# Kernel tuning notes

Hardware: AMD Instinct MI355X
Metric: run time of the kernel (lower is better)

The kernel has to match this reference:

```python
"""Hybrid diffusion / flow-matching backbone layer (parallel head groups, Hymba style).

Inputs:  x (BATCH, SEQ, D_MODEL) noisy latent tokens on a grid of width GRID_W,
         c (BATCH, D_MODEL) timestep + pooled condition vector,
         ctx (BATCH, CTX_LEN, D_MODEL) context tokens (un-noised prefix, no positions),
         c_ctx (D_MODEL,) learned modulation vector for context tokens, plus all weights.
Output:  (BATCH, SEQ, D_MODEL) latent stream after DEPTH layers and a final RMSNorm.

Per layer (same weights for context and latent tokens):
  macaron half-step SwiGLU FFN -> token mixing [GQA head group | bidirectional mLSTM head group]
  -> macaron half-step SwiGLU FFN, every sub-layer pre-RMSNorm + adaLN (shift, scale, gate).
"""
import jax, jax.numpy as jnp
from jax import lax


D_MODEL = 2048
BATCH = 8
SEQ = 2048
DEPTH = 1

GRID_W = 64
CTX_LEN = 256
HEAD_DIM = 128
MIX_WIDTH = D_MODEL
ATT_HEADS = MIX_WIDTH // 2 // HEAD_DIM
KV_HEADS = ATT_HEADS // 4
GROUP = ATT_HEADS // KV_HEADS
M_HEADS = (MIX_WIDTH - ATT_HEADS * HEAD_DIM) // HEAD_DIM
ATT_Q_W = ATT_HEADS * HEAD_DIM
KV_W = KV_HEADS * HEAD_DIM
M_W = M_HEADS * HEAD_DIM
N_GATES = 4 * M_HEADS
PROJ_WIDTH = ATT_Q_W + 2 * KV_W + 4 * M_W + N_GATES
SPLIT_POINTS = (ATT_Q_W, ATT_Q_W + KV_W, ATT_Q_W + 2 * KV_W, ATT_Q_W + 2 * KV_W + 2 * M_W,
                ATT_Q_W + 2 * KV_W + 3 * M_W, ATT_Q_W + 2 * KV_W + 4 * M_W)
AXIS_DIM = HEAD_DIM // 2
ROPE_THETA = 10000.0
Q_BLOCK = 128
MLSTM_CHUNK = 64
CONV_K = 5
D_FF = 256 * ((8 * D_MODEL // 3 + 255) // 256)
N_MOD = 9
RMS_EPS = 1e-6


def rms_norm(x, g):
    xf = x.astype(jnp.float32)
    y = xf * lax.rsqrt(jnp.mean(xf * xf, axis=-1, keepdims=True) + RMS_EPS)
    return (y * g.astype(jnp.float32)).astype(x.dtype)


def adaln(x, g, mod, i):
    return rms_norm(x, g) * (1 + mod[:, i + 1, None, :]) + mod[:, i, None, :]


def half_step_ffn(x, mod, i, g, w_up, w_down):
    h = adaln(x, g, mod, i)
    a, b = jnp.split(h @ w_up, 2, axis=-1)
    return x + 0.5 * mod[:, i + 2, None, :] * ((jax.nn.silu(a) * b) @ w_down)


def axial_rope_tables(rows):
    row = jnp.repeat(jnp.arange(rows), GRID_W).astype(jnp.float32)
    col = jnp.tile(jnp.arange(GRID_W), rows).astype(jnp.float32)
    inv = jnp.power(ROPE_THETA, -jnp.arange(0, AXIS_DIM, 2, dtype=jnp.float32) / AXIS_DIM)
    ang_r = row[:, None] * inv[None, :]
    ang_c = col[:, None] * inv[None, :]
    return (jnp.cos(ang_r), jnp.sin(ang_r), jnp.cos(ang_c), jnp.sin(ang_c))


def rotate_half(x, cos, sin):
    x1, x2 = jnp.split(x, 2, axis=-1)
    c, s = cos[:, None, :], sin[:, None, :]
    return jnp.concatenate([x1 * c - x2 * s, x2 * c + x1 * s], axis=-1)


def apply_axial_rope(x, rope):
    cr, sr, cc, sc = rope
    xr, xcol = jnp.split(x.astype(jnp.float32), 2, axis=-1)
    return jnp.concatenate([rotate_half(xr, cr, sr), rotate_half(xcol, cc, sc)], axis=-1).astype(x.dtype)


def short_conv(x, w, b):
    y = lax.conv_general_dilated(x, w[:, None, :].astype(x.dtype), window_strides=(1,),
                                 padding=[(CONV_K // 2, CONV_K // 2)],
                                 dimension_numbers=('NWC', 'WIO', 'NWC'),
                                 feature_group_count=x.shape[-1])
    return y + b


def mixer_projections(h, w_in, q_gain, k_gain, conv_w, conv_b, gate_b, rope):
    B, T, _ = h.shape
    aq, ak, av, mqk, mv, mo, gt = jnp.split(h @ w_in, SPLIT_POINTS, axis=-1)
    aq = rms_norm(aq.reshape(B, T, ATT_HEADS, HEAD_DIM), q_gain)
    ak = rms_norm(ak.reshape(B, T, KV_HEADS, HEAD_DIM), k_gain)
    if rope is not None:
        aq = apply_axial_rope(aq, rope)
        ak = apply_axial_rope(ak, rope)
    av = av.reshape(B, T, KV_HEADS, HEAD_DIM)
    mq, mk = jnp.split(jax.nn.silu(short_conv(mqk, conv_w, conv_b)), 2, axis=-1)
    mq = mq.reshape(B, T, M_HEADS, HEAD_DIM)
    mk = mk.reshape(B, T, M_HEADS, HEAD_DIM) * HEAD_DIM ** -0.5
    mv = mv.reshape(B, T, M_HEADS, HEAD_DIM)
    mo = jax.nn.sigmoid(mo)
    gt = (gt.astype(jnp.float32) + gate_b.astype(jnp.float32)).reshape(B, T, 4, M_HEADS)
    ig_f = gt[:, :, 0]
    lf_f = jax.nn.log_sigmoid(gt[:, :, 1])
    ig_b = gt[:, :, 2]
    lf_b = jax.nn.log_sigmoid(gt[:, :, 3])
    return (aq, ak, av), (mq, mk, mv, mo, ig_f, lf_f, ig_b, lf_b)


def attend(q, k, v):
    s = jnp.einsum('bqhgd,bkhd->bhgqk', q, k, preferred_element_type=jnp.float32) * HEAD_DIM ** -0.5
    p = jax.nn.softmax(s, axis=-1).astype(v.dtype)
    return jnp.einsum('bhgqk,bkhd->bqhgd', p, v)


def latent_attention(q, k_all, v_all):
    B, T = q.shape[:2]
    qb = q.reshape(B, T // Q_BLOCK, Q_BLOCK, KV_HEADS, GROUP, HEAD_DIM).swapaxes(0, 1)
    out = lax.map(lambda blk: attend(blk, k_all, v_all), qb)
    return out.swapaxes(0, 1).reshape(B, T, ATT_Q_W)


def mlstm_chunk(carry, inp):
    C0, n0, m0 = carry
    q, k, v, ig, lf = inp
    L = q.shape[2]
    b = jnp.cumsum(lf, axis=-1)
    lower = jnp.tril(jnp.ones((L, L), dtype=bool))
    d_log = jnp.where(lower, b[..., :, None] - b[..., None, :] + ig[..., None, :], -jnp.inf)
    inter = b + m0[..., None]
    m = jnp.maximum(inter, jnp.max(d_log, axis=-1))
    s = jnp.einsum('bhld,bhsd->bhls', q, k) * jnp.exp(d_log - m[..., None])
    a = jnp.exp(inter - m)
    num = jnp.einsum('bhls,bhsd->bhld', s, v) + a[..., None] * jnp.einsum('bhld,bhde->bhle', q, C0)
    den = jnp.abs(jnp.sum(s, axis=-1) + a * jnp.einsum('bhld,bhd->bhl', q, n0))
    h = num / jnp.maximum(den, jnp.exp(-m))[..., None]
    g = b[..., -1:] - b + ig
    total = b[..., -1] + m0
    m_new = jnp.maximum(total, jnp.max(g, axis=-1))
    wg = jnp.exp(g - m_new[..., None])
    decay = jnp.exp(total - m_new)
    C_new = decay[..., None, None] * C0 + jnp.einsum('bhs,bhsd,bhse->bhde', wg, k, v)
    n_new = decay[..., None] * n0 + jnp.einsum('bhs,bhsd->bhd', wg, k)
    return (C_new, n_new, m_new), h


def mlstm_scan(q, k, v, ig, lf, state):
    B, T, H, d = q.shape
    nc = T // MLSTM_CHUNK

    def chunks(a):
        a = a.astype(jnp.float32).reshape((B, nc, MLSTM_CHUNK) + a.shape[2:])
        return jnp.moveaxis(jnp.moveaxis(a, 3, 2), 1, 0)

    state, h = lax.scan(mlstm_chunk, state, (chunks(q), chunks(k), chunks(v), chunks(ig), chunks(lf)))
    h = jnp.moveaxis(jnp.moveaxis(h, 0, 1), 2, 3).reshape(B, T, H, d)
    return h, state


def mlstm_bidir(q, k, v, ig_f, lf_f, ig_b, lf_b, s_f, s_b):
    h_f, s_f = mlstm_scan(q, k, v, ig_f, lf_f, s_f)
    flip = lambda a: jnp.flip(a, axis=1)
    h_b, s_b = mlstm_scan(flip(q), flip(k), flip(v), flip(ig_b), flip(lf_b), s_b)
    return (h_f + flip(h_b)).astype(q.dtype), s_f, s_b


def mixer_output(att, hm, mo, m_gain, w_out):
    B, T = att.shape[:2]
    hm = rms_norm(hm, m_gain.reshape(M_HEADS, HEAD_DIM)) * mo.reshape(B, T, M_HEADS, HEAD_DIM)
    return jnp.concatenate([att.reshape(B, T, ATT_Q_W), hm.reshape(B, T, M_W)], axis=-1) @ w_out


def setup_inputs(seed: int = 0) -> dict:
    key = jax.random.key(seed)
    ks = jax.random.split(key, 20)
    D = D_MODEL
    nrm = lambda k, shape, scale: jax.random.normal(k, shape, jnp.float32) * scale
    f_bias = jnp.linspace(3.0, 6.0, M_HEADS, dtype=jnp.float32)
    gate_sel = jnp.array([0.0, 1.0, 0.0, 1.0], jnp.float32)
    gate_b = (nrm(ks[16], (DEPTH, 4, M_HEADS), 0.1)
              + gate_sel[None, :, None] * f_bias[None, None, :]).reshape(DEPTH, N_GATES)
    return {
        'x': nrm(ks[0], (BATCH, SEQ, D), 1.0),
        'c': nrm(ks[1], (BATCH, D), 1.0),
        'ctx': nrm(ks[2], (BATCH, CTX_LEN, D), 1.0),
        'c_ctx': nrm(ks[3], (D,), 1.0),
        'w_mod': nrm(ks[4], (DEPTH, D, N_MOD * D), 0.5 * D ** -0.5),
        'b_mod': nrm(ks[5], (DEPTH, N_MOD * D), 0.02),
        'g_norm': 1.0 + nrm(ks[6], (DEPTH, 3, D), 0.02),
        'w_ffn1_up': nrm(ks[7], (DEPTH, D, 2 * D_FF), D ** -0.5),
        'w_ffn1_down': nrm(ks[8], (DEPTH, D_FF, D), D_FF ** -0.5),
        'w_ffn2_up': nrm(ks[9], (DEPTH, D, 2 * D_FF), D ** -0.5),
        'w_ffn2_down': nrm(ks[10], (DEPTH, D_FF, D), D_FF ** -0.5),
        'w_in': nrm(ks[11], (DEPTH, D, PROJ_WIDTH), D ** -0.5),
        'q_gain': 1.0 + nrm(ks[12], (DEPTH, HEAD_DIM), 0.02),
        'k_gain': 1.0 + nrm(ks[13], (DEPTH, HEAD_DIM), 0.02),
        'conv_w': nrm(ks[14], (DEPTH, CONV_K, 2 * M_W), CONV_K ** -0.5),
        'conv_b': nrm(ks[15], (DEPTH, 2 * M_W), 0.02),
        'gate_b': gate_b,
        'm_gain': 1.0 + nrm(ks[17], (DEPTH, M_W), 0.02),
        'w_out': nrm(ks[18], (DEPTH, MIX_WIDTH, D), MIX_WIDTH ** -0.5),
        'g_final': 1.0 + nrm(ks[19], (D,), 0.02),
    }


def reference(x, c, ctx, c_ctx, w_mod, b_mod, g_norm, w_ffn1_up, w_ffn1_down, w_ffn2_up, w_ffn2_down,
              w_in, q_gain, k_gain, conv_w, conv_b, gate_b, m_gain, w_out, g_final):
    B, T, _ = x.shape
    ROWS = T // GRID_W
    rope = axial_rope_tables(ROWS)
    silu_c = jax.nn.silu(c)
    silu_cc = jax.nn.silu(c_ctx)[None, :]
    zero_state = (jnp.zeros((B, M_HEADS, HEAD_DIM, HEAD_DIM), jnp.float32),
                  jnp.zeros((B, M_HEADS, HEAD_DIM), jnp.float32),
                  jnp.zeros((B, M_HEADS), jnp.float32))
    xl, xc = x, ctx
    for l in range(DEPTH):
        mod_l = (silu_c @ w_mod[l] + b_mod[l]).reshape(B, N_MOD, D_MODEL)
        mod_c = (silu_cc @ w_mod[l] + b_mod[l]).reshape(1, N_MOD, D_MODEL)
        xl = half_step_ffn(xl, mod_l, 0, g_norm[l, 0], w_ffn1_up[l], w_ffn1_down[l])
        xc = half_step_ffn(xc, mod_c, 0, g_norm[l, 0], w_ffn1_up[l], w_ffn1_down[l])
        hl = adaln(xl, g_norm[l, 1], mod_l, 3)
        hc = adaln(xc, g_norm[l, 1], mod_c, 3)
        mix = (w_in[l], q_gain[l], k_gain[l], conv_w[l], conv_b[l], gate_b[l])
        (aq_l, ak_l, av_l), m_l = mixer_projections(hl, *mix, rope)
        (aq_c, ak_c, av_c), m_c = mixer_projections(hc, *mix, None)
        hm_c, st_f, st_b = mlstm_bidir(*m_c[:3], *m_c[4:], zero_state, zero_state)
        hm_l, _, _ = mlstm_bidir(*m_l[:3], *m_l[4:], st_f, st_b)
        att_l = latent_attention(aq_l, jnp.concatenate([ak_c, ak_l], axis=1),
                                 jnp.concatenate([av_c, av_l], axis=1))
        xl = xl + mod_l[:, 5, None, :] * mixer_output(att_l, hm_l, m_l[3], m_gain[l], w_out[l])
        xl = half_step_ffn(xl, mod_l, 6, g_norm[l, 2], w_ffn2_up[l], w_ffn2_down[l])
        if l + 1 < DEPTH:
            Bc, Tc = aq_c.shape[:2]
            att_c = attend(aq_c.reshape(Bc, Tc, KV_HEADS, GROUP, HEAD_DIM), ak_c, av_c)
            xc = xc + mod_c[:, 5, None, :] * mixer_output(att_c, hm_c, m_c[3], m_gain[l], w_out[l])
            xc = half_step_ffn(xc, mod_c, 6, g_norm[l, 2], w_ffn2_up[l], w_ffn2_down[l])
    return rms_norm(xl, g_final)
```

## Files before the change

kernel.hip:

```cpp
#include <hip/hip_runtime.h>
#include <hip/hip_cooperative_groups.h>
#include <cstdio>
#include <cstdint>
namespace cg = cooperative_groups;

#define LAS __attribute__((address_space(3)))
typedef unsigned short bf16_t;
typedef short bf16x8 __attribute__((ext_vector_type(8)));
typedef short s16x4 __attribute__((ext_vector_type(4)));
typedef float f32x4 __attribute__((ext_vector_type(4)));
typedef float f32x16 __attribute__((ext_vector_type(16)));
typedef unsigned u32x4 __attribute__((ext_vector_type(4)));
typedef unsigned u32x2 __attribute__((ext_vector_type(2)));

#ifndef PHMASK
#define PHMASK 0x1fff
#endif
#define HAS(k) ((PHMASK >> (k)) & 1)
#ifndef DUPMASK
#define DUPMASK 0
#endif
#ifndef MK_MULTI
#define MK_MULTI 0
#endif

constexpr int DM = 2048, NB = 8, TL = 2048, TCX = 256, NLAT = NB * TL, NCTX = NB * TCX, MR = NLAT + NCTX;
constexpr int DFF = 5632, NUP = 2 * DFF, PW = 5664, PWP = 5888, NMOD = 9, MODW = NMOD * DM;
constexpr int SKV = TCX + TL;
constexpr float RMS_EPS = 1e-6f;
constexpr int NPH = 13;

constexpr size_t al256(size_t x) { return (x + 255) / 256 * 256; }
constexpr size_t WS_MOD = 0;
constexpr size_t WS_CTR = WS_MOD + (size_t)9 * MODW * 4;
constexpr size_t WS_BAR = WS_CTR + 256;
constexpr size_t WS_RSS = al256(WS_BAR + 3456 * 4);
constexpr size_t WS_ROPE = WS_RSS + (size_t)NLAT * 4;
constexpr size_t WS_SW3 = al256(WS_ROPE + 4096 * 4);
constexpr size_t WS_WUP1 = WS_SW3 + (size_t)8 * NUP * 4;
constexpr size_t WS_WDN1 = WS_WUP1 + (size_t)NUP * DM * 2;
constexpr size_t WS_WIN = WS_WDN1 + (size_t)DM * DFF * 2;
constexpr size_t WS_WOUT = WS_WIN + (size_t)PWP * DM * 2;
constexpr size_t WS_WUP2 = WS_WOUT + (size_t)DM * DM * 2;
constexpr size_t WS_WDN2 = WS_WUP2 + (size_t)NUP * DM * 2;
constexpr size_t WS_H = WS_WDN2 + (size_t)DM * DFF * 2;
constexpr size_t WS_HID = WS_H + (size_t)MR * DM * 2;
constexpr size_t WS_Q = WS_HID;
constexpr size_t WS_K = WS_Q + (size_t)NLAT * 1024 * 2;
constexpr size_t WS_V = WS_K + (size_t)NB * SKV * 256 * 2;
constexpr size_t WS_MQK = WS_V + (size_t)NB * SKV * 256 * 2;
constexpr size_t WS_MV = WS_MQK + (size_t)MR * 2048 * 2;
constexpr size_t WS_MO = WS_MV + (size_t)MR * 1024 * 2;
constexpr size_t WS_GT = WS_MO + (size_t)NLAT * 1024 * 2;
constexpr size_t WS_PROJ_END = WS_GT + (size_t)MR * 32 * 4;
constexpr size_t WS_ATT = WS_HID + (size_t)MR * DFF * 2;
constexpr size_t WS_PART = WS_ATT;
constexpr size_t WS_XC = WS_ATT + (size_t)NLAT * 2048 * 2;
constexpr size_t WS_END = WS_XC + (size_t)NCTX * DM * 4;
static_assert(WS_PROJ_END <= WS_ATT, "projection outputs must fit in the hidden buffer");

constexpr int LDS_STAGE = 131072;
constexpr int LDS_RED = LDS_STAGE;
constexpr int LDS_CTL = LDS_STAGE + 8192;
constexpr int LDS_BYTES = LDS_CTL + 64;
constexpr int QS_LD = 136, JS_LD = 72;
constexpr int ML_QS = 0, ML_KS = ML_QS + 64 * QS_LD * 2, ML_KT = ML_KS + 64 * QS_LD * 2, ML_VT = ML_KT + 128 * 64 * 2, ML_PS = ML_VT + 144 * 64 * 2,
              ML_C0 = ML_PS + 64 * JS_LD * 2, ML_SC = ML_C0 + 144 * QS_LD * 2, ML_CW = ML_SC + 5 * 64 * 4, ML_CB = ML_CW + 5 * 256 * 4, ML_END = ML_CB + 256 * 4;
static_assert(ML_END <= LDS_BYTES, "mLSTM LDS");

struct Params {
    const float *x, *c, *ctx, *c_ctx, *w_mod, *b_mod, *g_norm, *w_up1, *w_dn1, *w_up2, *w_dn2, *w_in, *q_gain, *k_gain, *conv_w, *conv_b, *gate_b, *m_gain, *w_out, *g_final;
    float* out; unsigned char* ws; int ph_lo, ph_hi;
};

__device__ __forceinline__ int otid() { int t = threadIdx.x; asm volatile("" : "+v"(t)); return t; }
__device__ __forceinline__ unsigned cvt_pk_bf16(float lo, float hi) { unsigned r; asm volatile("v_cvt_pk_bf16_f32 %0, %1, %2" : "=v"(r) : "v"(lo), "v"(hi)); return r; }
__device__ __forceinline__ float bf2f(unsigned short v) { return __uint_as_float(((unsigned)v) << 16); }
__device__ __forceinline__ float silu_f(float x) { return x * __builtin_amdgcn_rcpf(1.0f + __expf(-x)); }
__device__ __forceinline__ float sigmoid_f(float x) { return __builtin_amdgcn_rcpf(1.0f + __expf(-x)); }
__device__ __forceinline__ float logsigmoid_f(float x) { return fminf(x, 0.f) - __logf(1.0f + __expf(-fabsf(x))); }

namespace pg8 {
constexpr int BM = 256, BK = 64, HALF = 128, HTB = HALF * BK * 2, NXCD = 8, WGM = 8;
__device__ __forceinline__ int lds_byte(int r, int c) { const int st = (r >> 4) * 2 + (c >> 5), rr = r & 15, cc = c & 31, ob = rr * 64 + cc * 2; return st * 1024 + (ob ^ (((ob >> 9) & 1) << 5)); }
__device__ __forceinline__ void stage_rc(int b, int& R, int& C) { const int st = b / 1024, sb = b % 1024, swz = sb ^ (((sb >> 9) & 1) << 5); R = (st >> 1) * 16 + swz / 64; C = (st & 1) * 32 + (swz % 64) / 2; }
__device__ __forceinline__ int perm32(int rho) { const int n = rho >> 4, i = rho & 15; return 8 * (i >> 2) + 4 * n + (i & 3); }
struct Unit { int pm, pn, ks; };
struct Gemm { const bf16_t* A; const bf16_t* Bt; int M, N, K, ld; };
struct StaticOrder {
    int nM, nN, nwg, G, c, pm0, nNr;
    __device__ void init(int M, int N, int G_, int c_, int pm0_ = 0, int ksplit = 1) { nM = M / BM; nNr = N / BM; nN = nNr * ksplit; nwg = nM * nN; G = G_; c = c_; pm0 = pm0_; }
    __device__ bool next(int i, Unit& u) const {
        const long L = (long)i * G + c; if (L >= nwg) return false;
        int wgid = (int)L; { const int q = nwg / NXCD, r = nwg % NXCD, xcd = wgid % NXCD, off = wgid / NXCD; wgid = (xcd < r ? xcd * (q + 1) : r * (q + 1) + (xcd - r) * q) + off; }
        const int nig = WGM * nN, gid = wgid / nig, fm = gid * WGM, gsz = (nM - fm) < WGM ? (nM - fm) : WGM;
        u.pm = pm0 + fm + ((wgid % nig) % gsz); const int pe = (wgid % nig) / gsz; u.pn = pe % nNr; u.ks = pe / nNr; return true;
    }
};

template <class Epi>
__device__ __forceinline__ void gemm_phase(LAS unsigned char* lds, const Gemm g, const StaticOrder& S, const Epi& E) {
    const int tid = otid(), wid = __builtin_amdgcn_readfirstlane(tid >> 6), lane = tid & 63, wr = wid >> 2, wc = wid & 3, fr = lane & 15, fq = lane >> 4;
    const int K = g.K, nt = K / BK;
    unsigned voffA[2], voffB[2];
#pragma unroll
    for (int i = 0; i < 2; ++i) { int R, C; stage_rc(tid * 16 + i * 8192, R, C); const int Rb = Epi::PERM ? ((R & ~31) + perm32(R & 31)) : R;
        voffA[i] = (unsigned)(R * g.ld + C) * 2u; voffB[i] = (unsigned)(Rb * g.ld + C) * 2u; }
    const size_t kstep = (size_t)(BK * 2);
    const size_t hstep = (size_t)HALF * g.ld * 2;
    const size_t ksB = (size_t)K * 2;
    const size_t tstep = 2 * hstep;
    const unsigned ldsw = (unsigned)wid * 1024u;
    const int aoff = lds_byte(wr * 64 + fr, fq * 8), boff = lds_byte(wc * 32 + fr, fq * 8);
#define PG8_SA(b, h) (((b) * 2 + (h)) * HTB)
#define PG8_SB(b, h) ((4 + (b) * 2 + (h)) * HTB)
#define PG8_STAGE(bufoff, gbase, voff) do { _Pragma("unroll") for (int _i = 0; _i < 2; ++_i) \
        __builtin_amdgcn_global_load_lds((const unsigned*)((const char*)(gbase) + (voff)[_i]), (LAS unsigned*)(lds + (bufoff) + ldsw + _i * 8192), 16, 0, 0); } while (0)
#define PG8_LDA(dst, b, h) do { _Pragma("unroll") for (int m = 0; m < 4; ++m) _Pragma("unroll") for (int k = 0; k < 2; ++k) dst[m][k] = *(const LAS bf16x8*)(lds + PG8_SA(b, h) + aoff + m * 2048 + k * 1024); } while (0)
#define PG8_LDB(dst, b, h) do { _Pragma("unroll") for (int n = 0; n < 2; ++n) _Pragma("unroll") for (int k = 0; k < 2; ++k) dst[n][k] = *(const LAS bf16x8*)(lds + PG8_SB(b, h) + boff + n * 2048 + k * 1024); } while (0)
#define PG8_MMA(ai, bj, At, Bt) do { __builtin_amdgcn_s_setprio(1); _Pragma("unroll") for (int m = 0; m < 4; ++m) _Pragma("unroll") for (int n = 0; n < 2; ++n) _Pragma("unroll") for (int k = 0; k < 2; ++k) \
        acc[ai][bj][m][n] = __builtin_amdgcn_mfma_f32_16x16x32_bf16(Bt[n][k], At[m][k], acc[ai][bj][m][n], 0, 0, 0); __builtin_amdgcn_s_setprio(0); } while (0)
#define PG8_WAIT_V(n) asm volatile("s_waitcnt vmcnt(" #n ")" ::: "memory")
#define PG8_WAIT_L(n) asm volatile("s_waitcnt lgkmcnt(" #n ")" ::: "memory")
#define PG8_BAR __builtin_amdgcn_s_barrier()
#define PG8_SCHED __builtin_amdgcn_sched_barrier(0)
    Unit cur, nxt; int ui = 0;
    if (!S.next(0, cur)) return;
    f32x4 acc[2][2][4][2];
#pragma unroll
    for (int a = 0; a < 2; ++a)
#pragma unroll
        for (int b = 0; b < 2; ++b)
#pragma unroll
            for (int m = 0; m < 4; ++m)
#pragma unroll
                for (int n = 0; n < 2; ++n) acc[a][b][m][n] = (f32x4){0.f, 0.f, 0.f, 0.f};
    bf16x8 At[4][2], B0[2][2], B1[2][2];
    typename Epi::Pre pre;
    const char* cA = (const char*)g.A + (size_t)cur.pm * tstep + cur.ks * ksB; const char* cB = (const char*)g.Bt + (size_t)cur.pn * tstep + cur.ks * ksB;
    PG8_STAGE(PG8_SB(0, 0), cB, voffB); PG8_STAGE(PG8_SA(0, 0), cA, voffA); PG8_STAGE(PG8_SB(0, 1), cB + hstep, voffB); PG8_STAGE(PG8_SA(0, 1), cA + hstep, voffA);
    if (wr == 1) PG8_BAR;
    PG8_WAIT_V(4); PG8_BAR;
    PG8_STAGE(PG8_SB(1, 0), cB + kstep, voffB); PG8_STAGE(PG8_SA(1, 0), cA + kstep, voffA); PG8_STAGE(PG8_SB(1, 1), cB + hstep + kstep, voffB);
    PG8_WAIT_V(6); PG8_BAR;
    for (;;) {
        const bool has_next = S.next(ui + 1, nxt);
        const char* nA = has_next ? (const char*)g.A + (size_t)nxt.pm * tstep + nxt.ks * ksB : cA; const char* nB = has_next ? (const char*)g.Bt + (size_t)nxt.pn * tstep + nxt.ks * ksB : cB;
        for (int t = 0; t < nt; t += 2) {
            const bool last = (t == nt - 2);
            if (last) E.prefetch(pre, cur, wr, wc, fr, fq);
            const char* a1 = cA + (size_t)(t + 1) * kstep;
            const char* a2 = last ? nA : cA + (size_t)(t + 2) * kstep; const char* b2 = last ? nB : cB + (size_t)(t + 2) * kstep;
            const char* a3 = a2 + kstep; const char* b3 = b2 + kstep;
            PG8_LDB(B0, 0, 0); PG8_SCHED; PG8_LDA(At, 0, 0); PG8_STAGE(PG8_SA(1, 1), a1 + hstep, voffA);
            PG8_WAIT_L(8); PG8_BAR; PG8_WAIT_L(0); PG8_MMA(0, 0, At, B0); PG8_BAR; PG8_SCHED;
            PG8_LDB(B1, 0, 1); PG8_STAGE(PG8_SB(0, 0), b2, voffB);
            PG8_BAR; PG8_WAIT_L(0); PG8_MMA(0, 1, At, B1); PG8_BAR;
            PG8_LDA(At, 0, 1); PG8_STAGE(PG8_SA(0, 0), a2, voffA);
            PG8_BAR; PG8_WAIT_L(0); PG8_MMA(1, 0, At, B0); PG8_BAR; PG8_SCHED;
            PG8_STAGE(PG8_SB(0, 1), b2 + hstep, voffB);
            PG8_WAIT_V(6); PG8_BAR; PG8_MMA(1, 1, At, B1); PG8_BAR;
            PG8_LDB(B0, 1, 0); PG8_SCHED; PG8_LDA(At, 1, 0); PG8_STAGE(PG8_SA(0, 1), a2 + hstep, voffA);
            PG8_WAIT_L(8); PG8_BAR; PG8_WAIT_L(0); PG8_MMA(0, 0, At, B0); PG8_BAR; PG8_SCHED;
            PG8_LDB(B1, 1, 1); PG8_STAGE(PG8_SB(1, 0), b3, voffB);
            PG8_BAR; PG8_WAIT_L(0); PG8_MMA(0, 1, At, B1); PG8_BAR;
            PG8_LDA(At, 1, 1); PG8_STAGE(PG8_SA(1, 0), a3, voffA);
            PG8_BAR; PG8_WAIT_L(0); PG8_MMA(1, 0, At, B0); PG8_BAR; PG8_SCHED;
            PG8_STAGE(PG8_SB(1, 1), b3 + hstep, voffB);
            PG8_WAIT_V(6); PG8_BAR; PG8_MMA(1, 1, At, B1); PG8_BAR;
        }
        E(acc, cur, wr, wc, fr, fq, pre);
        if (!has_next) break;
#pragma unroll
        for (int a = 0; a < 2; ++a)
#pragma unroll
            for (int b = 0; b < 2; ++b)
#pragma unroll
                for (int m = 0; m < 4; ++m)
#pragma unroll
                    for (int n = 0; n < 2; ++n) acc[a][b][m][n] = (f32x4){0.f, 0.f, 0.f, 0.f};
        cur = nxt; cA = nA; cB = nB; ++ui;
    }
    PG8_WAIT_V(0);
    if (wr == 0) PG8_BAR;
    PG8_BAR;
#undef PG8_SA
#undef PG8_SB
#undef PG8_STAGE
#undef PG8_LDA
#undef PG8_LDB
#undef PG8_MMA
#undef PG8_WAIT_V
#undef PG8_WAIT_L
#undef PG8_BAR
#undef PG8_SCHED
}
}

struct EpiSwiglu {
    static constexpr bool PERM = true;
    bf16_t* H; const float* rss; const bf16_t* sW;
    struct Pre { float rq[8]; u32x2 sa[2], sb[2]; };
    __device__ __forceinline__ void prefetch(Pre& q, const pg8::Unit& u, int wr, int wc, int fr, int fq) const {
#pragma unroll
        for (int n = 0; n < 2; ++n) { q.sa[n] = (u32x2){0u, 0u}; q.sb[n] = q.sa[n]; }
#pragma unroll
        for (int i = 0; i < 8; ++i) q.rq[i] = 0.f;
        if (rss != nullptr) { const bf16_t* bp = sW + (size_t)(u.pm >> 3) * NUP + u.pn * 256 + wc * 32 + 8 * fq; const float* rp = rss + u.pm * 256 + wr * 64 + fr;
#pragma unroll
            for (int n = 0; n < 2; ++n) { q.sa[n] = *(const u32x2*)(bp + 4 * n); q.sb[n] = *(const u32x2*)(bp + 128 + 4 * n); }
#pragma unroll
            for (int i = 0; i < 8; ++i) q.rq[i] = rp[(i >> 2) * 128 + (i & 3) * 16]; }
    }
    __device__ __forceinline__ void operator()(const f32x4 (&acc)[2][2][4][2], const pg8::Unit& u, int wr, int wc, int fr, int fq, const Pre& q) const {
        const int row0 = u.pm * 256 + wr * 64 + fr, col0 = u.pn * 128 + wc * 32 + 8 * fq;
        const bool fx = rss != nullptr;
        f32x4 sa[2], sb[2];
#pragma unroll
        for (int n = 0; n < 2; ++n) {
            sa[n] = (f32x4){__uint_as_float(q.sa[n].x << 16), __uint_as_float(q.sa[n].x & 0xffff0000u), __uint_as_float(q.sa[n].y << 16), __uint_as_float(q.sa[n].y & 0xffff0000u)};
            sb[n] = (f32x4){__uint_as_float(q.sb[n].x << 16), __uint_as_float(q.sb[n].x & 0xffff0000u), __uint_as_float(q.sb[n].y << 16), __uint_as_float(q.sb[n].y & 0xffff0000u)}; }
#pragma unroll
        for (int ai = 0; ai < 2; ++ai)
#pragma unroll
            for (int m = 0; m < 4; ++m) {
                const int row = row0 + ai * 128 + m * 16;
                bf16_t* rowp = H + (size_t)row * DFF + col0;
                const float rs = fx ? rsqrtf(q.rq[ai * 4 + m] * (1.0f / DM) + RMS_EPS) : 1.0f;
                const f32x4 a0 = acc[ai][0][m][0] * rs + sa[0], a1 = acc[ai][0][m][1] * rs + sa[1], b0 = acc[ai][1][m][0] * rs + sb[0], b1 = acc[ai][1][m][1] * rs + sb[1];
                float v[8];
#pragma unroll
                for (int j = 0; j < 4; ++j) { v[j] = silu_f(a0[j]) * b0[j]; v[4 + j] = silu_f(a1[j]) * b1[j]; }
                u32x4 w; w.x = cvt_pk_bf16(v[0], v[1]); w.y = cvt_pk_bf16(v[2], v[3]); w.z = cvt_pk_bf16(v[4], v[5]); w.w = cvt_pk_bf16(v[6], v[7]);
                *(u32x4*)rowp = w;
            }
    }
};
struct EpiResid {
    static constexpr bool PERM = false;
    struct Pre {}; __device__ __forceinline__ void prefetch(Pre&, const pg8::Unit&, int, int, int, int) const {}
    const float* x_in; float* out_l; unsigned char* wsb; const float* gnorm; int ph;
    __device__ __forceinline__ void operator()(const f32x4 (&acc)[2][2][4][2], const pg8::Unit& u, int wr, int wc, int fr, int fq, const Pre&) const {
        const float* resid_l = ph == 3 ? x_in : out_l; const float* resid_c = nullptr; float* out_c = nullptr;
        const float* mod = (const float*)(wsb + WS_MOD); const int gidx = ph == 3 ? 2 : (ph == 8 ? 5 : 8); const float coef = ph == 8 ? 1.0f : 0.5f;
        bf16_t* xb = ph == 8 ? (bf16_t*)(wsb + WS_H) : nullptr; float* rss = (float*)(wsb + WS_RSS); const float* gn = gnorm + 2 * DM; const int sidx = 7;
        const bool isctx = u.pm >= 64; const int b = isctx ? 8 : (u.pm >> 3);
        const int row0 = (isctx ? (u.pm - 64) : u.pm) * 256 + wr * 64 + fr, col0 = u.pn * 256 + wc * 32 + 4 * fq;
        const float* gp = mod + (size_t)(b * NMOD + gidx) * DM + col0;
        const float* rb = isctx ? resid_c : resid_l; float* ob = isctx ? out_c : out_l;
        const bool doxb = xb != nullptr;
        f32x4 gv[2][2], gm[2][2];
#pragma unroll
        for (int bj = 0; bj < 2; ++bj)
#pragma unroll
            for (int n = 0; n < 2; ++n) { gv[bj][n] = *(const f32x4*)(gp + bj * 128 + n * 16) * coef; gm[bj][n] = (f32x4){0.f, 0.f, 0.f, 0.f}; }
        if (doxb) { const float* sp = mod + (size_t)(b * NMOD + sidx) * DM + col0;
#pragma unroll
            for (int bj = 0; bj < 2; ++bj)
#pragma unroll
                for (int n = 0; n < 2; ++n) gm[bj][n] = *(const f32x4*)(gn + col0 + bj * 128 + n * 16) * (*(const f32x4*)(sp + bj * 128 + n * 16) + 1.0f); }
#pragma unroll
        for (int ai = 0; ai < 2; ++ai)
#pragma unroll
            for (int m = 0; m < 4; ++m) {
                const size_t o = (size_t)(row0 + ai * 128 + m * 16) * DM + col0;
                float ss = 0.f;
#pragma unroll
                for (int bj = 0; bj < 2; ++bj)
#pragma unroll
                    for (int n = 0; n < 2; ++n) { const f32x4 r = *(const f32x4*)(rb + o + bj * 128 + n * 16); const f32x4 v = r + gv[bj][n] * acc[ai][bj][m][n]; *(f32x4*)(ob + o + bj * 128 + n * 16) = v;
                        if (doxb) { ss += v[0] * v[0] + v[1] * v[1] + v[2] * v[2] + v[3] * v[3]; const f32x4 y = v * gm[bj][n]; u32x2 w; w.x = cvt_pk_bf16(y[0], y[1]); w.y = cvt_pk_bf16(y[2], y[3]); *(u32x2*)(xb + o + bj * 128 + n * 16) = w; } }
                if (doxb) { ss += __shfl_xor(ss, 16); ss += __shfl_xor(ss, 32); if (fq == 0) atomicAdd(rss + row0 + ai * 128 + m * 16, ss); }
            }
    }
};
struct EpiPartial {
    static constexpr bool PERM = false;
    float* P;
    struct Pre {}; __device__ __forceinline__ void prefetch(Pre&, const pg8::Unit&, int, int, int, int) const {}
    __device__ __forceinline__ void operator()(const f32x4 (&acc)[2][2][4][2], const pg8::Unit& u, int wr, int wc, int fr, int fq, const Pre&) const {
        const int row0 = (u.pm - 64) * 256 + wr * 64 + fr, col0 = u.pn * 256 + wc * 32 + 4 * fq;
        float* ob = P + (size_t)u.ks * NCTX * DM;
#pragma unroll
        for (int ai = 0; ai < 2; ++ai)
#pragma unroll
            for (int m = 0; m < 4; ++m) {
                const size_t o = (size_t)(row0 + ai * 128 + m * 16) * DM + col0;
#pragma unroll
                for (int bj = 0; bj < 2; ++bj)
#pragma unroll
                    for (int n = 0; n < 2; ++n) *(f32x4*)(ob + o + bj * 128 + n * 16) = acc[ai][bj][m][n];
            }
    }
};
__device__ __forceinline__ int win_src(int slot) {
    if (slot >= PW) return -1;
    if (slot >= 1280) return slot;
    const int head = slot >> 7, s = slot & 127, wc = s >> 5, n = (s >> 4) & 1, fq = (s >> 2) & 3, j = s & 3;
    return head * 128 + (wc >> 1) * 64 + n * 32 + (wc & 1) * 16 + fq * 4 + j;
}
struct EpiWin {
    static constexpr bool PERM = false;
    bf16_t *Q, *K, *V, *MQK, *MV, *MO; float* GT; const float *qg, *kg, *gb, *rope; LAS float* red;
    __device__ __forceinline__ void st4(bf16_t* p, f32x4 v) const { u32x2 w; w.x = cvt_pk_bf16(v[0], v[1]); w.y = cvt_pk_bf16(v[2], v[3]); *(u32x2*)p = w; }
    struct Pre {}; __device__ __forceinline__ void prefetch(Pre&, const pg8::Unit&, int, int, int, int) const {}
    __device__ __forceinline__ void operator()(const f32x4 (&acc)[2][2][4][2], const pg8::Unit& u, int wr, int wc, int fr, int fq, const Pre&) const {
        asm volatile("" : "+v"(fr), "+v"(fq));
        const int pn = u.pn; const bool isctx = u.pm >= 64;
        const int rt0 = wr * 64 + fr;
        const int grow0 = u.pm * 256 + rt0;
        if (pn <= 4) {
            const float* gain = pn < 4 ? qg : kg;
            const int d1 = (wc >> 1) * 64 + (wc & 1) * 16 + 4 * fq;
            const f32x4 g1 = *(const f32x4*)(gain + d1), g2 = *(const f32x4*)(gain + d1 + 32);
#pragma unroll
            for (int ai = 0; ai < 2; ++ai)
#pragma unroll
                for (int m = 0; m < 4; ++m)
#pragma unroll
                    for (int bj = 0; bj < 2; ++bj) {
                        const f32x4 a = acc[ai][bj][m][0], c = acc[ai][bj][m][1];
                        float ss = a[0] * a[0] + a[1] * a[1] + a[2] * a[2] + a[3] * a[3] + c[0] * c[0] + c[1] * c[1] + c[2] * c[2] + c[3] * c[3];
                        ss += __shfl_xor(ss, 16); ss += __shfl_xor(ss, 32);
                        if (fq == 0) red[((rt0 + ai * 128 + m * 16) * 2 + bj) * 4 + wc] = ss;
                    }
            asm volatile("s_waitcnt lgkmcnt(0)" ::: "memory"); __builtin_amdgcn_s_barrier(); asm volatile("" ::: "memory");
#pragma unroll
            for (int ai = 0; ai < 2; ++ai)
#pragma unroll
                for (int m = 0; m < 4; ++m) {
                    const int rl = rt0 + ai * 128 + m * 16, gr = grow0 + ai * 128 + m * 16;
                    int bidx, tok; if (isctx) { bidx = (gr - NLAT) >> 8; tok = (gr - NLAT) & 255; } else { bidx = gr >> 11; tok = gr & 2047; }
                    f32x4 cs = (f32x4){1.f, 1.f, 1.f, 1.f}, sn = (f32x4){0.f, 0.f, 0.f, 0.f};
                    if (!isctx) { const int pos = (wc >> 1) ? (tok & 63) : (tok >> 6); const int ro = pos * 32 + (wc & 1) * 16 + 4 * fq; cs = *(const f32x4*)(rope + ro); sn = *(const f32x4*)(rope + 2048 + ro); }
#pragma unroll
                    for (int bj = 0; bj < 2; ++bj) {
                        const f32x4 pr = *(const LAS f32x4*)(red + (rl * 2 + bj) * 4);
                        const float rs = __builtin_amdgcn_rsqf((pr[0] + pr[1] + pr[2] + pr[3]) * (1.0f / 128.0f) + RMS_EPS);
                        const f32x4 x1 = acc[ai][bj][m][0] * rs * g1, x2 = acc[ai][bj][m][1] * rs * g2;
                        const f32x4 y1 = x1 * cs - x2 * sn, y2 = x2 * cs + x1 * sn;
                        if (pn < 4) { if (!isctx) { bf16_t* qp = Q + (size_t)gr * 1024 + (pn * 2 + bj) * 128 + d1; st4(qp, y1); st4(qp + 32, y2); } }
                        else { bf16_t* kp = K + ((size_t)bidx * SKV + (isctx ? tok : TCX + tok)) * 256 + bj * 128 + d1; st4(kp, y1); st4(kp + 32, y2); }
                    }
                    __builtin_amdgcn_sched_barrier(0);
                }
        } else {
            const int cc0 = wc * 32 + 4 * fq;
#pragma unroll
            for (int ai = 0; ai < 2; ++ai)
#pragma unroll
                for (int m = 0; m < 4; ++m) {
                    const int gr = grow0 + ai * 128 + m * 16;
                    int bidx, tok; if (isctx) { bidx = (gr - NLAT) >> 8; tok = (gr - NLAT) & 255; } else { bidx = gr >> 11; tok = gr & 2047; }
#pragma unroll
                    for (int bj = 0; bj < 2; ++bj)
#pragma unroll
                        for (int n = 0; n < 2; ++n) {
                            const int cc = cc0 + bj * 128 + n * 16; const f32x4 v = acc[ai][bj][m][n];
                            if (pn == 5) st4(V + ((size_t)bidx * SKV + (isctx ? tok : TCX + tok)) * 256 + cc, v);
                            else if (pn < 14) st4(MQK + (size_t)gr * 2048 + (pn - 6) * 256 + cc, v);
                            else if (pn < 18) st4(MV + (size_t)gr * 1024 + (pn - 14) * 256 + cc, v);
                            else if (pn < 22) { if (!isctx) { f32x4 s; s[0] = sigmoid_f(v[0]); s[1] = sigmoid_f(v[1]); s[2] = sigmoid_f(v[2]); s[3] = sigmoid_f(v[3]); st4(MO + (size_t)gr * 1024 + (pn - 18) * 256 + cc, s); } }
                            else if (cc < 32) {
                                f32x4 t = v + *(const f32x4*)(gb + cc);
                                if (fq >= 2) { t[0] = logsigmoid_f(t[0]); t[1] = logsigmoid_f(t[1]); t[2] = logsigmoid_f(t[2]); t[3] = logsigmoid_f(t[3]); }
                                *(f32x4*)(GT + (size_t)gr * 32 + cc) = t;
                            }
                        }
                    __builtin_amdgcn_sched_barrier(0);
                }
        }
    }
};

__device__ __forceinline__ int up_src(int slot) { const int pn = slot >> 8, r = slot & 255; return (r >> 7) * DFF + pn * 128 + (r & 127); }
template <int MAP  >
__device__ __forceinline__ void prep_tile(const float* __restrict__ W, int Nsrc, bf16_t* __restrict__ Bt, int Kdim, int nt, int kt, LAS float* tl) {
    const int tid = otid();
    { const int n4 = tid & 63, kk = tid >> 6; const int slot = nt * 256 + 4 * n4;
      const int src = MAP == 0 ? slot : (MAP == 1 ? up_src(slot) : win_src(slot));
      f32x4 v[8];
#pragma unroll
      for (int pss = 0; pss < 8; ++pss) { v[pss] = (f32x4){0.f, 0.f, 0.f, 0.f}; if (src >= 0) v[pss] = *(const f32x4*)(W + (size_t)(kt * 64 + kk + pss * 8) * Nsrc + src); }
#pragma unroll
      for (int pss = 0; pss < 8; ++pss) *(LAS f32x4*)(tl + (kk + pss * 8) * 260 + 4 * n4) = v[pss]; }
    __syncthreads();
    { const int n = tid >> 1, kh = (tid & 1) * 32;
#pragma unroll
      for (int q = 0; q < 4; ++q) { float v[8];
#pragma unroll
          for (int e = 0; e < 8; ++e) v[e] = tl[(kh + q * 8 + e) * 260 + n];
          u32x4 w; w.x = cvt_pk_bf16(v[0], v[1]); w.y = cvt_pk_bf16(v[2], v[3]); w.z = cvt_pk_bf16(v[4], v[5]); w.w = cvt_pk_bf16(v[6], v[7]);
          *(u32x4*)(Bt + (size_t)(nt * 256 + n) * Kdim + kt * 64 + kh + q * 8) = w; } }
    __syncthreads();
}
__device__ __forceinline__ void prep_weights(const Params& p, LAS unsigned char* lds, int grp, int idx, int n) {
    LAS float* tl = (LAS float*)lds;
    constexpr int T_UP = (NUP / 256) * (DM / 64), T_DN = (DM / 256) * (DFF / 64), T_IN = (PWP / 256) * (DM / 64), T_OUT = (DM / 256) * (DM / 64);
    const int tot = grp == 0 ? T_UP : (grp == 1 ? T_DN + T_IN + T_OUT : T_UP + T_DN);
    for (int t = idx; t < tot; t += n) {
        int q = t;
        if (grp == 1) {
            if (q < T_DN) { prep_tile<0>(p.w_dn1, DM, (bf16_t*)(p.ws + WS_WDN1), DFF, q % (DM / 256), q / (DM / 256), tl); continue; } q -= T_DN;
            if (q < T_IN) { prep_tile<2>(p.w_in, PW, (bf16_t*)(p.ws + WS_WIN), DM, q % (PWP / 256), q / (PWP / 256), tl); continue; } q -= T_IN;
            prep_tile<0>(p.w_out, DM, (bf16_t*)(p.ws + WS_WOUT), DM, q % (DM / 256), q / (DM / 256), tl);
        } else {
            const float* wu = grp == 0 ? p.w_up1 : p.w_up2;
            if (q < T_UP) { prep_tile<1>(wu, NUP, (bf16_t*)(p.ws + (grp == 0 ? WS_WUP1 : WS_WUP2)), DM, q % (NUP / 256), q / (NUP / 256), tl); continue; } q -= T_UP;
            prep_tile<0>(p.w_dn2, DM, (bf16_t*)(p.ws + WS_WDN2), DFF, q % (DM / 256), q / (DM / 256), tl);
        }
    }
}
__device__ __forceinline__ void phase_prep(const Params& p, LAS unsigned char* lds, bool do_mod) {
    const int tid = otid(), G = gridDim.x, bid = blockIdx.x;
    float* mod = (float*)(p.ws + WS_MOD);
    LAS float* sv = (LAS float*)lds;
    LAS float* red = (LAS float*)(lds + 9 * 512 * 4);
    for (int item = bid; do_mod && item < 576; item += G) {
        const int cb = item >> 2, ks = item & 3;
        for (int i = tid; i < 9 * 512; i += 512) { const int b = i >> 9, k = i & 511; const float cv = b < 8 ? p.c[b * DM + ks * 512 + k] : p.c_ctx[ks * 512 + k]; sv[i] = silu_f(cv); }
        __syncthreads();
        const int c4 = tid & 31, kr = tid >> 5;
        f32x4 a[9];
#pragma unroll
        for (int b = 0; b < 9; ++b) a[b] = (f32x4){0.f, 0.f, 0.f, 0.f};
        for (int kk = kr; kk < 512; kk += 16) {
            const f32x4 w = *(const f32x4*)(p.w_mod + (size_t)(ks * 512 + kk) * MODW + cb * 128 + c4 * 4);
#pragma unroll
            for (int b = 0; b < 9; ++b) a[b] += w * sv[b * 512 + kk];
        }
#pragma unroll
        for (int b = 0; b < 9; ++b) *(LAS f32x4*)(red + (kr * 9 + b) * 128 + c4 * 4) = a[b];
        __syncthreads();
        for (int o = tid; o < 9 * 128; o += 512) { const int b = o >> 7, cidx = o & 127; float s = 0.f;
#pragma unroll
            for (int r = 0; r < 16; ++r) s += red[(r * 9 + b) * 128 + cidx];
            const int col = cb * 128 + cidx; if (ks == 0) s += p.b_mod[col];
            atomicAdd(mod + (size_t)b * MODW + col, s); }
        __syncthreads();
    }
    if (bid == G - 1) { float* rope = (float*)(p.ws + WS_ROPE);
        for (int i = tid; i < 2048; i += 512) { const int pos = i >> 5, idx = i & 31; const float inv = exp2f(-(float)idx * (13.287712379549449f / 32.0f)); const float ang = (float)pos * inv;
            rope[i] = cosf(ang); rope[2048 + i] = sinf(ang); } }
    prep_weights(p, lds, 0, bid, G);
}

template <int MODE>
__device__ __forceinline__ void phase_rows(const float* src_l, const float* src_c, int nrows, const float* g, const float* mod, int midx, bf16_t* outb, float* outf, const float* part) {
    const int wave = otid() >> 6, lane = otid() & 63;
    const int stride = gridDim.x * 8;
    for (int r0 = blockIdx.x * 8 + wave; r0 < nrows; r0 += 2 * stride) {
        f32x4 v[2][8]; float ss[2] = {0.f, 0.f};
#pragma unroll
        for (int q = 0; q < 2; ++q) {
            const int r = r0 + q * stride;
            if (r < nrows) {
                const bool isctx = r >= NLAT; const float* xp = isctx ? src_c + (size_t)(r - NLAT) * DM : src_l + (size_t)r * DM;
#pragma unroll
                for (int k = 0; k < 8; ++k) v[q][k] = *(const f32x4*)(xp + (k * 64 + lane) * 4);
                if (isctx && part) {
                    const float* gt = mod + (size_t)(8 * NMOD + 2) * DM; const float* pp = part + (size_t)(r - NLAT) * DM;
#pragma unroll
                    for (int k = 0; k < 8; ++k) { const int c = (k * 64 + lane) * 4;
                        const f32x4 sum = (*(const f32x4*)(pp + c) + *(const f32x4*)(pp + (size_t)NCTX * DM + c)) + (*(const f32x4*)(pp + (size_t)2 * NCTX * DM + c) + *(const f32x4*)(pp + (size_t)3 * NCTX * DM + c));
                        v[q][k] += *(const f32x4*)(gt + c) * 0.5f * sum; }
                }
#pragma unroll
                for (int k = 0; k < 8; ++k) ss[q] += v[q][k][0] * v[q][k][0] + v[q][k][1] * v[q][k][1] + v[q][k][2] * v[q][k][2] + v[q][k][3] * v[q][k][3];
            }
        }
#pragma unroll
        for (int o = 32; o >= 1; o >>= 1) { ss[0] += __shfl_xor(ss[0], o); ss[1] += __shfl_xor(ss[1], o); }
#pragma unroll
        for (int q = 0; q < 2; ++q) {
            const int r = r0 + q * stride;
            if (r < nrows) {
                const float rs = rsqrtf(ss[q] * (1.0f / DM) + RMS_EPS);
                if (MODE == 0) {
                    const int b = r >= NLAT ? 8 : (r >> 11);
                    const float* sh = mod + (size_t)(b * NMOD + midx) * DM; const float* sc = sh + DM;
#pragma unroll
                    for (int k = 0; k < 8; ++k) { const int c = (k * 64 + lane) * 4; const f32x4 gg = *(const f32x4*)(g + c), s1 = *(const f32x4*)(sc + c), s0 = *(const f32x4*)(sh + c);
                        const f32x4 y = v[q][k] * rs * gg * (s1 + 1.0f) + s0; u32x2 w; w.x = cvt_pk_bf16(y[0], y[1]); w.y = cvt_pk_bf16(y[2], y[3]); *(u32x2*)(outb + (size_t)r * DM + c) = w; }
                } else {
#pragma unroll
                    for (int k = 0; k < 8; ++k) { const int c = (k * 64 + lane) * 4; const f32x4 gg = *(const f32x4*)(g + c); *(f32x4*)(outf + (size_t)r * DM + c) = v[q][k] * rs * gg; }
                }
            }
        }
    }
}

namespace att {
constexpr int D = 128, NW = 8, QBLK = 32, KVBLK = 64;
constexpr float SCALE = 0.088388347648318440f, THR = 8.f;
constexpr int LDQ = 1024, LDK = 256, LDO = 2048;
constexpr size_t SHM_V = KVBLK * D * 2, SHM_K = KVBLK * D * 2, SHM_ATTN = 2 * SHM_V + 2 * SHM_K + NW * 64 * 4;
#define KSWZ(row, colB) ((row) * 256 + ((colB) ^ (((row) & 7) << 4)))
#define SBAR() __builtin_amdgcn_sched_barrier(0)
__device__ __forceinline__ int crow(int r, int hi) { return (r & 3) + 8 * (r >> 2) + 4 * hi; }
__device__ __forceinline__ void partialSM(f32x16& p0, f32x16& p1, float& m_reg, float& mn, float& alpha) {
  constexpr float C = SCALE * 1.4426950408889634f;
  float pmax = p0[0]; for (int r = 1; r < 16; ++r) pmax = fmaxf(pmax, p0[r]); for (int r = 0; r < 16; ++r) pmax = fmaxf(pmax, p1[r]);
  { auto rr = __builtin_amdgcn_permlane32_swap(__float_as_uint(pmax), __float_as_uint(pmax), false, false);
    pmax = fmaxf(__uint_as_float(rr[0]), __uint_as_float(rr[1])); }
  if (__builtin_expect(__all(pmax - m_reg <= THR / SCALE), 1)) { mn = m_reg; alpha = 1.f; }
  else { mn = fmaxf(m_reg, pmax); alpha = __builtin_amdgcn_exp2f((m_reg - mn) * C); m_reg = mn; }
  float mnC = -mn * C;
  for (int r = 0; r < 16; ++r) p0[r] = fmaf(p0[r], C, mnC); for (int r = 0; r < 16; ++r) p1[r] = fmaf(p1[r], C, mnC);
  for (int r = 0; r < 16; ++r) p0[r] = __builtin_amdgcn_exp2f(p0[r]);
}
__device__ __forceinline__ void finishSM(f32x16& p0, f32x16& p1, float alpha, float& l_reg, bf16x8& pa0, bf16x8& pa1, bf16x8& pa2, bf16x8& pa3) {
  for (int r = 0; r < 16; ++r) p1[r] = __builtin_amdgcn_exp2f(p1[r]);
  float ps = 0; for (int r = 0; r < 16; ++r) ps += p0[r]; for (int r = 0; r < 16; ++r) ps += p1[r];
  { auto rr = __builtin_amdgcn_permlane32_swap(__float_as_uint(ps), __float_as_uint(ps), false, false);
    ps = __uint_as_float(rr[0]) + __uint_as_float(rr[1]); }
  l_reg = l_reg * alpha + ps;
#define PK4(P, BASE, OUT) do { unsigned a0 = cvt_pk_bf16(P[BASE + 0], P[BASE + 1]), a1 = cvt_pk_bf16(P[BASE + 2], P[BASE + 3]);   \
    unsigned b0 = cvt_pk_bf16(P[BASE + 4], P[BASE + 5]), b1 = cvt_pk_bf16(P[BASE + 6], P[BASE + 7]);                              \
    auto r0 = __builtin_amdgcn_permlane32_swap(a0, b0, false, false); auto r1 = __builtin_amdgcn_permlane32_swap(a1, b1, false, false); \
    u32x4 w = {r0[0], r1[0], r0[1], r1[1]}; OUT = *reinterpret_cast<bf16x8*>(&w); } while (0)
  PK4(p0, 0, pa0); PK4(p0, 8, pa1); PK4(p1, 0, pa2); PK4(p1, 8, pa3);
#undef PK4
}
__device__ __forceinline__ void qkt(f32x16& p0, f32x16& p1, const bf16_t* Ks, const bf16x8* qr, int r32, int hi) {
  p0 = f32x16{}; p1 = f32x16{};
  for (int d0 = 0; d0 < 8; ++d0) { int cb = (d0 * 16 + hi * 8) * 2;
    bf16x8 b0 = *reinterpret_cast<const bf16x8*>((const char*)Ks + KSWZ(r32, cb));
    bf16x8 b1 = *reinterpret_cast<const bf16x8*>((const char*)Ks + KSWZ(32 + r32, cb));
    p0 = __builtin_amdgcn_mfma_f32_32x32x16_bf16(b0, qr[d0], p0, 0, 0, 0);
    p1 = __builtin_amdgcn_mfma_f32_32x32x16_bf16(b1, qr[d0], p1, 0, 0, 0); }
}
__device__ __forceinline__ int v_st(int k, int c) { const int kk = (k & ~0xC) | ((k & 4) << 1) | ((k & 8) >> 1); return ((kk >> 3) * 4 + (c >> 5)) * 512 + ((kk & 7) * 32 + (c & 31)) * 2; }
__device__ __forceinline__ int v_rd_base(int lane) { return ((lane & 3) << 3) | (((lane >> 2) & 3) << 6) | (((lane >> 4) & 1) << 5) | (((lane >> 5) & 1) << 8); }
constexpr int v_rd_off(int d0, int ks, int half) { return d0 * 512 + ks * 4096 + half * 2048; }
template <int OFF> __device__ __forceinline__ s16x4 tr_read(int vb) {
  s16x4 r; asm volatile("ds_read_b64_tr_b16 %0, %1 offset:%2" : "=&v"(r) : "v"(vb), "i"(OFF) : "memory"); return r;
}
template <int D0> __device__ __forceinline__ void pv_one(f32x16& od, int vb, bf16x8 pa0, bf16x8 pa1, bf16x8 pa2, bf16x8 pa3) {
  const s16x4 l0 = tr_read<v_rd_off(D0, 0, 0)>(vb), h0 = tr_read<v_rd_off(D0, 0, 1)>(vb), l1 = tr_read<v_rd_off(D0, 1, 0)>(vb), h1 = tr_read<v_rd_off(D0, 1, 1)>(vb);
  const s16x4 l2 = tr_read<v_rd_off(D0, 2, 0)>(vb), h2 = tr_read<v_rd_off(D0, 2, 1)>(vb), l3 = tr_read<v_rd_off(D0, 3, 0)>(vb), h3 = tr_read<v_rd_off(D0, 3, 1)>(vb);
  asm volatile("s_waitcnt lgkmcnt(0)" ::: "memory"); SBAR();
#define PK(L, H) (bf16x8){L[0], L[1], L[2], L[3], H[0], H[1], H[2], H[3]}
  od = __builtin_amdgcn_mfma_f32_32x32x16_bf16(pa0, PK(l0, h0), od, 0, 0, 0);
  od = __builtin_amdgcn_mfma_f32_32x32x16_bf16(pa1, PK(l1, h1), od, 0, 0, 0);
  od = __builtin_amdgcn_mfma_f32_32x32x16_bf16(pa2, PK(l2, h2), od, 0, 0, 0);
  od = __builtin_amdgcn_mfma_f32_32x32x16_bf16(pa3, PK(l3, h3), od, 0, 0, 0);
#undef PK
}
__device__ __forceinline__ void pv_d0(f32x16* o, int vb, bf16x8 pa0, bf16x8 pa1, bf16x8 pa2, bf16x8 pa3) {
  pv_one<0>(o[0], vb, pa0, pa1, pa2, pa3); pv_one<1>(o[1], vb, pa0, pa1, pa2, pa3); pv_one<2>(o[2], vb, pa0, pa1, pa2, pa3); pv_one<3>(o[3], vb, pa0, pa1, pa2, pa3);
}
__device__ __forceinline__ void attn_dense_body(const bf16_t* __restrict__ Qb, const bf16_t* __restrict__ Kh, const bf16_t* __restrict__ Vh, bf16_t* __restrict__ Ob, int seq, char* lds) {
  const int tid = otid(), wid = tid >> 6, lane = tid & 63, r32 = lane & 31, hi = lane >> 5;
  bf16_t* V_lds = (bf16_t*)lds; bf16_t* K_lds = (bf16_t*)(lds + 2 * SHM_V);
  float* ws = (float*)(lds + 2 * SHM_V + 2 * SHM_K) + wid * 64; float* li_l = ws; float* al_l = ws + 32;
  float m_reg = -1e30f, l_reg = 0; f32x16 o[4] = {}; bf16x8 qr[8];
  const bf16_t* Qw = Qb + (long)(wid * QBLK + r32) * LDQ + hi * 8;
#pragma unroll
  for (int d0 = 0; d0 < 8; ++d0) qr[d0] = *reinterpret_cast<const bf16x8*>(Qw + d0 * 16);
  const int sr = tid >> 4, sc = (tid & 15) * 8, vst0 = v_st(sr, sc), vst1 = v_st(32 + sr, sc);
  const int vb0 = (int)(uintptr_t)V_lds + v_rd_base(lane);
  struct { bf16x8 vs0, vs1, ks0, ks1; } sr_[2];
#define SLOAD(i, k0) do { sr_[i].vs0 = *reinterpret_cast<const bf16x8*>(&Vh[(long)((k0) + sr) * LDK + sc]); sr_[i].vs1 = *reinterpret_cast<const bf16x8*>(&Vh[(long)((k0) + 32 + sr) * LDK + sc]); \
    sr_[i].ks0 = *reinterpret_cast<const bf16x8*>(&Kh[(long)((k0) + sr) * LDK + sc]); sr_[i].ks1 = *reinterpret_cast<const bf16x8*>(&Kh[(long)((k0) + 32 + sr) * LDK + sc]); } while (0)
#define SWRITE(b, i) do { *(bf16x8*)((char*)V_lds + (b) * SHM_V + vst0) = sr_[i].vs0;          \
    *(bf16x8*)((char*)V_lds + (b) * SHM_V + vst1) = sr_[i].vs1; int kc = sc * 2;               \
    *(bf16x8*)((char*)K_lds + (b) * SHM_K + KSWZ(sr, kc)) = sr_[i].ks0;                       \
    *(bf16x8*)((char*)K_lds + (b) * SHM_K + KSWZ(32 + sr, kc)) = sr_[i].ks1; } while (0)
#define SWAIT() asm volatile("s_waitcnt vmcnt(4)" ::: "memory")
#define RESC(a) do { if (__any((a) < 1.f)) { if (hi == 0) al_l[r32] = (a); asm volatile("s_waitcnt lgkmcnt(0)" ::: "memory"); \
    for (int d = 0; d < 4; ++d) for (int r = 0; r < 16; ++r) o[d][r] *= al_l[crow(r, hi)]; } } while (0)
  f32x16 pA0, pA1, pB0, pB1; float mnA, mnB, alA, alB; bf16x8 pa0, pa1, pa2, pa3; const int NT = seq / KVBLK;
  constexpr int SE = 0, SO = 1;
  SLOAD(SE, 0); asm volatile("s_waitcnt vmcnt(0)" ::: "memory"); SWRITE(0, SE); __syncthreads();
  qkt(pA0, pA1, K_lds, qr, r32, hi); partialSM(pA0, pA1, m_reg, mnA, alA);
  SLOAD(SO, KVBLK); if (2 < NT) SLOAD(SE, 2 * KVBLK);
  SWAIT(); SWRITE(1, SO); __syncthreads();
  for (int j = 1; j + 1 < NT; j += 2) {
    SBAR(); qkt(pB0, pB1, (bf16_t*)((char*)K_lds + SHM_K), qr, r32, hi);
    finishSM(pA0, pA1, alA, l_reg, pa0, pa1, pa2, pa3); SBAR();
    SLOAD(SO, (j + 2) * KVBLK); SBAR();
    pv_d0(o, vb0, pa0, pa1, pa2, pa3); partialSM(pB0, pB1, m_reg, mnB, alB);
    __syncthreads(); SWAIT(); SWRITE(0, SE);
    RESC(alB); __syncthreads();
    SBAR(); qkt(pA0, pA1, K_lds, qr, r32, hi);
    finishSM(pB0, pB1, alB, l_reg, pa0, pa1, pa2, pa3); SBAR();
    if (j + 3 < NT) SLOAD(SE, (j + 3) * KVBLK); SBAR();
    pv_d0(o, vb0 + (int)SHM_V, pa0, pa1, pa2, pa3); partialSM(pA0, pA1, m_reg, mnA, alA);
    __syncthreads(); SWAIT(); SWRITE(1, SO);
    RESC(alA); __syncthreads();
  }
  SBAR(); qkt(pB0, pB1, (bf16_t*)((char*)K_lds + SHM_K), qr, r32, hi);
  finishSM(pA0, pA1, alA, l_reg, pa0, pa1, pa2, pa3); SBAR();
  pv_d0(o, vb0, pa0, pa1, pa2, pa3); partialSM(pB0, pB1, m_reg, mnB, alB);
  __syncthreads(); RESC(alB);
  finishSM(pB0, pB1, alB, l_reg, pa0, pa1, pa2, pa3); SBAR();
  pv_d0(o, vb0 + (int)SHM_V, pa0, pa1, pa2, pa3);
  if (hi == 0) li_l[r32] = l_reg; asm volatile("s_waitcnt lgkmcnt(0)" ::: "memory");
  float rli[16];
#pragma unroll
  for (int r = 0; r < 16; ++r) rli[r] = __builtin_amdgcn_rcpf(li_l[crow(r, hi)]);
  bf16_t* Ow = Ob + (long)(wid * QBLK) * LDO;
#pragma unroll
  for (int r = 0; r < 16; ++r) { int orow = crow(r, hi);
    for (int d0 = 0; d0 < 4; ++d0) Ow[(long)orow * LDO + d0 * 32 + r32] = (bf16_t)(cvt_pk_bf16(o[d0][r] * rli[r], 0.f) & 0xffffu); }
#undef SLOAD
#undef SWRITE
#undef SWAIT
#undef RESC
}
}

__device__ __forceinline__ void attn_unit(const Params& p, unsigned char* lds_generic, int u) {
    const int qb = u & 7, g = (u >> 3) & 3, kvh = (u >> 5) & 1, b = u >> 6, hq = kvh * 4 + g;
    const bf16_t* Q = (const bf16_t*)(p.ws + WS_Q) + ((size_t)(b * TL + qb * 256)) * 1024 + hq * 128;
    const bf16_t* K = (const bf16_t*)(p.ws + WS_K) + (size_t)b * SKV * 256 + kvh * 128;
    const bf16_t* V = (const bf16_t*)(p.ws + WS_V) + (size_t)b * SKV * 256 + kvh * 128;
    bf16_t* O = (bf16_t*)(p.ws + WS_ATT) + ((size_t)(b * TL + qb * 256)) * 2048 + hq * 128;
    __syncthreads();
    att::attn_dense_body(Q, K, V, O, SKV, (char*)lds_generic);
}

__device__ __forceinline__ int jsw(int r, int c) { return r * 64 + ((((c) >> 3) ^ ((r ^ (r >> 3)) & 7)) << 3) + (c & 7); }
__device__ __forceinline__ f32x4 mfma16(bf16x8 a, bf16x8 b, f32x4 c) { return __builtin_amdgcn_mfma_f32_16x16x32_bf16(a, b, c, 0, 0, 0); }
__device__ __forceinline__ void mlstm_stream(const Params& p, LAS unsigned char* lds, int sid) {
    const int tid = otid(), w = __builtin_amdgcn_readfirstlane(tid >> 6), lane = tid & 63, fr = lane & 15, fq = lane >> 4;
    const int dir = sid & 1, h = (sid >> 1) & 7, b = sid >> 4;
    LAS bf16_t* Qs = (LAS bf16_t*)(lds + ML_QS); LAS bf16_t* Ks = (LAS bf16_t*)(lds + ML_KS); LAS bf16_t* KT = (LAS bf16_t*)(lds + ML_KT);
    LAS bf16_t* VT = (LAS bf16_t*)(lds + ML_VT); LAS bf16_t* Ps = (LAS bf16_t*)(lds + ML_PS); LAS bf16_t* C0 = (LAS bf16_t*)(lds + ML_C0);
    LAS float* sc_u = (LAS float*)(lds + ML_SC); LAS float* sc_pm = sc_u + 64; LAS float* sc_a = sc_u + 128; LAS float* sc_e = sc_u + 192;
    LAS float* cw = (LAS float*)(lds + ML_CW); LAS float* cbv = (LAS float*)(lds + ML_CB);
    const bf16_t* MQK = (const bf16_t*)(p.ws + WS_MQK); const bf16_t* MV = (const bf16_t*)(p.ws + WS_MV); const float* GT = (const float*)(p.ws + WS_GT);
    bf16_t* HO = (bf16_t*)(p.ws + WS_H) + (size_t)dir * NLAT * 1024;
    const int cg8 = (tid & 15) * 8, rg = tid >> 4, tl0 = 2 * rg;
    const int i0 = dir ? 63 - tl0 : tl0, i1 = dir ? i0 - 1 : i0 + 1, ie = dir ? i1 : i0;
    __syncthreads();
    for (int i = tid; i < 16 * 64; i += 512) VT[128 * 64 + i] = 0x3F80;
    for (int i = tid; i < 5 * 256; i += 512) { const int j = i >> 8, c = i & 255; cw[i] = p.conv_w[j * 2048 + (c < 128 ? h * 128 + c : 1024 + h * 128 + (c - 128))]; }
    for (int i = tid; i < 256; i += 512) cbv[i] = p.conv_b[i < 128 ? h * 128 + i : 1024 + h * 128 + (i - 128)];
    f32x4 C[9];
#pragma unroll
    for (int i = 0; i < 9; ++i) C[i] = (f32x4){0.f, 0.f, 0.f, 0.f};
    float m0 = 0.f;
    bf16x8 xq[6], xk[6], xv0, xv1; float g_ig, g_lf;
#define ML_CHUNK(ci_, lat_, chunk_, TS_, rbase_, t0_) const bool lat_ = (ci_) >= 4; const int chunk_ = lat_ ? (dir ? 35 - (ci_) : (ci_) - 4) : (dir ? 3 - (ci_) : (ci_)); \
        const int TS_ = lat_ ? TL : TCX; const size_t rbase_ = lat_ ? (size_t)b * TL : (size_t)NLAT + (size_t)b * TCX; const int t0_ = chunk_ * 64;
#define ML_LOAD(ci_) do { ML_CHUNK(ci_, l_, c_, ts_, rb_, t_) \
        { const int tl = dir ? 63 - lane : lane; const size_t row = rb_ + t_ + tl; g_ig = GT[row * 32 + dir * 16 + h]; g_lf = GT[row * 32 + dir * 16 + 8 + h]; } \
        _Pragma("unroll") for (int rr = 0; rr < 6; ++rr) { const int sl = t_ + tl0 - 2 + rr; xq[rr] = (bf16x8){0, 0, 0, 0, 0, 0, 0, 0}; xk[rr] = xq[rr]; \
            if (sl >= 0 && sl < ts_) { const bf16_t* src = MQK + (rb_ + sl) * 2048 + h * 128 + cg8; xq[rr] = *(const bf16x8*)src; xk[rr] = *(const bf16x8*)(src + 1024); } } \
        xv0 = *(const bf16x8*)(MV + (rb_ + t_ + tl0) * 1024 + h * 128 + cg8); xv1 = *(const bf16x8*)(MV + (rb_ + t_ + tl0 + 1) * 1024 + h * 128 + cg8); } while (0)
    ML_LOAD(0);
    __syncthreads();
    for (int ci = 0; ci < 36; ++ci) {
        ML_CHUNK(ci, lat, chunk, TS, rbase, t0)
        (void)TS;
        float wgt, decay, m0n;
        {
            float bc = g_lf;
#pragma unroll
            for (int d = 1; d < 64; d <<= 1) { const float v = __shfl_up(bc, d); if (lane >= d) bc += v; }
            const float uu = g_ig - bc; float px = uu;
#pragma unroll
            for (int d = 1; d < 64; d <<= 1) { const float v = __shfl_up(px, d); if (lane >= d) px = fmaxf(px, v); }
            const float pm = fmaxf(m0, px);
            const float bL = __shfl(bc, 63), pmL = __shfl(pm, 63);
            wgt = __expf(uu - pmL); decay = __expf(m0 - pmL); m0n = bL + pmL;
            if (w == 0) { sc_u[lane] = uu; sc_pm[lane] = pm; sc_a[lane] = __expf(m0 - pm); sc_e[lane] = __expf(-bc - pm); }
        }
        {
            const float w0 = __shfl(wgt, i0), w1 = __shfl(wgt, i1);
#pragma unroll
            for (int qk = 0; qk < 2; ++qk) {
                if (qk == 0 && !lat) continue;
                float y0[8], y1[8];
#pragma unroll
                for (int e = 0; e < 8; ++e) { y0[e] = cbv[qk * 128 + cg8 + e]; y1[e] = y0[e]; }
#pragma unroll
                for (int j = 0; j < 5; ++j) {
                    const f32x4 wa = *(const LAS f32x4*)(cw + j * 256 + qk * 128 + cg8), wb = *(const LAS f32x4*)(cw + j * 256 + qk * 128 + cg8 + 4);
#pragma unroll
                    for (int e = 0; e < 8; ++e) { const float wv = e < 4 ? wa[e] : wb[e - 4]; const bf16x8 xa = qk ? xk[j] : xq[j], xb = qk ? xk[j + 1] : xq[j + 1];
                        y0[e] += wv * bf2f((unsigned short)xa[e]); y1[e] += wv * bf2f((unsigned short)xb[e]); }
                }
                const float ksc = qk ? 0.08838834764831845f : 1.0f;
#pragma unroll
                for (int e = 0; e < 8; ++e) { y0[e] = silu_f(y0[e]) * ksc; y1[e] = silu_f(y1[e]) * ksc; }
                LAS bf16_t* dst = qk ? Ks : Qs;
                u32x4 p0, p1; p0.x = cvt_pk_bf16(y0[0], y0[1]); p0.y = cvt_pk_bf16(y0[2], y0[3]); p0.z = cvt_pk_bf16(y0[4], y0[5]); p0.w = cvt_pk_bf16(y0[6], y0[7]);
                p1.x = cvt_pk_bf16(y1[0], y1[1]); p1.y = cvt_pk_bf16(y1[2], y1[3]); p1.z = cvt_pk_bf16(y1[4], y1[5]); p1.w = cvt_pk_bf16(y1[6], y1[7]);
                *(LAS u32x4*)(dst + i0 * QS_LD + cg8) = p0; *(LAS u32x4*)(dst + i1 * QS_LD + cg8) = p1;
                if (qk) {
#pragma unroll
                    for (int e = 0; e < 8; ++e) { const float a0 = y0[e] * w0, a1 = y1[e] * w1; *(LAS unsigned*)(KT + jsw(cg8 + e, ie)) = dir ? cvt_pk_bf16(a1, a0) : cvt_pk_bf16(a0, a1); }
                }
            }
#pragma unroll
            for (int e = 0; e < 8; ++e) { const unsigned lo = (unsigned short)(dir ? xv1[e] : xv0[e]), hi = (unsigned short)(dir ? xv0[e] : xv1[e]); *(LAS unsigned*)(VT + jsw(cg8 + e, ie)) = lo | (hi << 16); }
        }
        if (ci + 1 < 36) ML_LOAD(ci + 1);
        __syncthreads();
        if (lat) {
            const int it = w >> 1;
#pragma unroll
            for (int jj = 0; jj < 2; ++jj) {
                const int jt = (w & 1) * 2 + jj;
                f32x4 s = (f32x4){0.f, 0.f, 0.f, 0.f};
                if (jt <= it) {
#pragma unroll
                    for (int ks = 0; ks < 4; ++ks) { const bf16x8 a = *(const LAS bf16x8*)(Ks + (jt * 16 + fr) * QS_LD + ks * 32 + fq * 8), bb = *(const LAS bf16x8*)(Qs + (it * 16 + fr) * QS_LD + ks * 32 + fq * 8); s = mfma16(a, bb, s); }
                    const int i = it * 16 + fr, j0 = jt * 16 + 4 * fq; const float pmi = sc_pm[i]; const f32x4 uj = *(const LAS f32x4*)(sc_u + j0);
#pragma unroll
                    for (int r = 0; r < 4; ++r) s[r] = (j0 + r <= i) ? s[r] * __expf(uj[r] - pmi) : 0.f;
                }
                u32x2 pw; pw.x = cvt_pk_bf16(s[0], s[1]); pw.y = cvt_pk_bf16(s[2], s[3]);
                *(LAS u32x2*)(Ps + (it * 16 + fr) * JS_LD + jt * 16 + 4 * fq) = pw;
            }
#pragma unroll
            for (int nt = 0; nt < 9; ++nt) { u32x2 cwd; cwd.x = cvt_pk_bf16(C[nt][0], C[nt][1]); cwd.y = cvt_pk_bf16(C[nt][2], C[nt][3]); *(LAS u32x2*)(C0 + (nt * 16 + fr) * QS_LD + w * 16 + 4 * fq) = cwd; }
        }
        {
            const bf16x8 a0 = *(const LAS bf16x8*)(KT + jsw(w * 16 + fr, fq * 8)), a1 = *(const LAS bf16x8*)(KT + jsw(w * 16 + fr, 32 + fq * 8));
#pragma unroll
            for (int nt = 0; nt < 9; ++nt) { C[nt] *= decay;
                C[nt] = mfma16(a0, *(const LAS bf16x8*)(VT + jsw(nt * 16 + fr, fq * 8)), C[nt]); C[nt] = mfma16(a1, *(const LAS bf16x8*)(VT + jsw(nt * 16 + fr, 32 + fq * 8)), C[nt]); }
        }
        __syncthreads();
        if (lat) {
            const int it = w >> 1, dvh = w & 1, i = it * 16 + fr;
            f32x4 ac[5];
#pragma unroll
            for (int t = 0; t < 5; ++t) ac[t] = (f32x4){0.f, 0.f, 0.f, 0.f};
#pragma unroll
            for (int ks = 0; ks < 4; ++ks) { const bf16x8 bq = *(const LAS bf16x8*)(Qs + i * QS_LD + ks * 32 + fq * 8);
#pragma unroll
                for (int t = 0; t < 5; ++t) { const int row = (t < 4 ? (dvh * 4 + t) * 16 : 128) + fr; ac[t] = mfma16(*(const LAS bf16x8*)(C0 + row * QS_LD + ks * 32 + fq * 8), bq, ac[t]); } }
            const float ai = sc_a[i];
#pragma unroll
            for (int t = 0; t < 5; ++t) ac[t] *= ai;
#pragma unroll
            for (int ks = 0; ks < 2; ++ks) { const bf16x8 bp = *(const LAS bf16x8*)(Ps + i * JS_LD + ks * 32 + fq * 8);
#pragma unroll
                for (int t = 0; t < 5; ++t) { const int row = (t < 4 ? (dvh * 4 + t) * 16 : 128) + fr; ac[t] = mfma16(*(const LAS bf16x8*)(VT + jsw(row, ks * 32 + fq * 8)), bp, ac[t]); } }
            const float den = fmaxf(fabsf(ac[4][0]), sc_e[i]); const float rd = 1.0f / den;
            const size_t row = rbase + t0 + (dir ? 63 - i : i);
#pragma unroll
            for (int t = 0; t < 4; ++t) { u32x2 hw; hw.x = cvt_pk_bf16(ac[t][0] * rd, ac[t][1] * rd); hw.y = cvt_pk_bf16(ac[t][2] * rd, ac[t][3] * rd);
                *(u32x2*)(HO + row * 1024 + h * 128 + (dvh * 4 + t) * 16 + 4 * fq) = hw; }
        }
        m0 = m0n;
        __syncthreads();
    }
#undef ML_LOAD
#undef ML_CHUNK
}

__device__ __forceinline__ void phase_combine(const Params& p) {
    const bf16_t* HF = (const bf16_t*)(p.ws + WS_H); const bf16_t* HB = HF + (size_t)NLAT * 1024; const bf16_t* MO = (const bf16_t*)(p.ws + WS_MO);
    bf16_t* AT = (bf16_t*)(p.ws + WS_ATT);
    const int tid = otid(), c8 = (tid & 127) * 8, rq = tid >> 7;
    f32x4 g0 = *(const f32x4*)(p.m_gain + c8), g1 = *(const f32x4*)(p.m_gain + c8 + 4);
    for (int r = blockIdx.x * 4 + rq; r < NLAT; r += gridDim.x * 4) {
        const bf16x8 a = *(const bf16x8*)(HF + (size_t)r * 1024 + c8), bb = *(const bf16x8*)(HB + (size_t)r * 1024 + c8), mo = *(const bf16x8*)(MO + (size_t)r * 1024 + c8);
        float x[8], ss = 0.f;
#pragma unroll
        for (int e = 0; e < 8; ++e) { x[e] = bf2f((unsigned short)a[e]) + bf2f((unsigned short)bb[e]); ss += x[e] * x[e]; }
        ss += __shfl_xor(ss, 1); ss += __shfl_xor(ss, 2); ss += __shfl_xor(ss, 4); ss += __shfl_xor(ss, 8);
        const float rs = rsqrtf(ss * (1.0f / 128.0f) + RMS_EPS);
        float y[8];
#pragma unroll
        for (int e = 0; e < 8; ++e) y[e] = x[e] * rs * (e < 4 ? g0[e] : g1[e - 4]) * bf2f((unsigned short)mo[e]);
        u32x4 wv; wv.x = cvt_pk_bf16(y[0], y[1]); wv.y = cvt_pk_bf16(y[2], y[3]); wv.z = cvt_pk_bf16(y[4], y[5]); wv.w = cvt_pk_bf16(y[6], y[7]);
        *(u32x4*)(AT + (size_t)r * 2048 + 1024 + c8) = wv;
    }
}

__device__ __forceinline__ void phase_shiftw(const float* mod, int sidx, const bf16_t* Bt, int nslots, bf16_t* sW) {
    const int wave = otid() >> 6, lane = otid() & 63;
    const int per = (nslots + gridDim.x - 1) / gridDim.x, s0 = blockIdx.x * per;
    for (int i0 = wave; i0 < per; i0 += 24) {
        bf16x8 rv[3][4];
#pragma unroll
        for (int j = 0; j < 3; ++j) { const int sl = s0 + i0 + 8 * j; const bool ok = (i0 + 8 * j < per) && sl < nslots;
#pragma unroll
            for (int q = 0; q < 4; ++q) rv[j][q] = ok ? *(const bf16x8*)(Bt + (size_t)sl * DM + (q * 64 + lane) * 8) : (bf16x8){0, 0, 0, 0, 0, 0, 0, 0}; }
        for (int b = 0; b < 8; ++b) {
            const float* sh = mod + (size_t)(b * NMOD + sidx) * DM;
            float a[3] = {0.f, 0.f, 0.f};
#pragma unroll
            for (int q = 0; q < 4; ++q) { const f32x4 sA = *(const f32x4*)(sh + (q * 64 + lane) * 8), sB = *(const f32x4*)(sh + (q * 64 + lane) * 8 + 4);
#pragma unroll
                for (int j = 0; j < 3; ++j)
#pragma unroll
                    for (int e = 0; e < 8; ++e) a[j] += bf2f((unsigned short)rv[j][q][e]) * (e < 4 ? sA[e] : sB[e - 4]); }
#pragma unroll
            for (int j = 0; j < 3; ++j) {
#pragma unroll
                for (int o = 32; o >= 1; o >>= 1) a[j] += __shfl_xor(a[j], o);
                const int sl = s0 + i0 + 8 * j; if (lane == 0 && (i0 + 8 * j < per) && sl < nslots) sW[(size_t)b * nslots + sl] = (bf16_t)(cvt_pk_bf16(a[j], 0.f) & 0xffffu); }
        }
    }
}

#define XB_TMO      128
#define XB_XCNT(j)  (256  + 64 * (j))
#define XB_XSUB(j)  (1280 + 64 * (j))
#define XB_XGEN(j)  (2304 + 64 * (j))
#define XB_TOP      3328
#define XB_TOPGEN   3392
#define XCD_BAR_WORDS 3456
#define XB_SPIN_CAP (1u << 22)
__device__ __forceinline__ unsigned xb_ld(unsigned* p)              { return __hip_atomic_load(p, __ATOMIC_RELAXED, __HIP_MEMORY_SCOPE_AGENT); }
__device__ __forceinline__ unsigned xb_add(unsigned* p, unsigned v) { return __hip_atomic_fetch_add(p, v, __ATOMIC_RELAXED, __HIP_MEMORY_SCOPE_AGENT); }
__device__ __forceinline__ unsigned xb_xcc_id() { return (unsigned)__builtin_amdgcn_s_getreg((3 << 11) | 20) & 0xFu; }
#define XB_SPIN(cond, bar) do { unsigned _sp = 0; while (cond) { __builtin_amdgcn_s_sleep(1); \
    if ((++_sp & 255u) == 0u) { if (xb_ld(&(bar)[XB_TMO])) break; if (_sp > XB_SPIN_CAP) { atomicAdd(&(bar)[XB_TMO], 1u); break; } } } } while (0)
struct XcdBarrier { unsigned* bar; unsigned x; volatile LAS unsigned* st; };
__device__ __forceinline__ XcdBarrier xcd_barrier_post(unsigned* bar, volatile LAS unsigned* st) {
    XcdBarrier b; b.bar = bar; b.x = xb_xcc_id(); b.st = st;
    if (threadIdx.x == 0) (void)xb_add(&bar[XB_XCNT(b.x)], 1u);
    return b;
}
__device__ __forceinline__ void xcd_barrier_complete(unsigned* bar, unsigned x, unsigned& nloc, unsigned& nx) {
    const unsigned G = gridDim.x * gridDim.y * gridDim.z;
    unsigned sum, cnt, mine, sp = 0u;
    for (;;) {
        sum = 0u; cnt = 0u; mine = 0u;
#pragma unroll
        for (unsigned j = 0; j < 16; ++j) { const unsigned c = xb_ld(&bar[XB_XCNT(j)]); sum += c; cnt += (c > 0u) ? 1u : 0u; mine = (j == x) ? c : mine; }
        if (sum == G) break;
        __builtin_amdgcn_s_sleep(1);
        if ((++sp & 255u) == 0u) { if (xb_ld(&bar[XB_TMO])) break; if (sp > XB_SPIN_CAP) { atomicAdd(&bar[XB_TMO], 1u); break; } }
    }
    nloc = mine > 0u ? mine : 1u; nx = cnt > 0u ? cnt : 1u;
}
__device__ __forceinline__ void xcd_barrier(const XcdBarrier& b) {
    asm volatile("s_waitcnt vmcnt(0)" ::: "memory");
    __syncthreads();
    if (threadIdx.x == 0) {
        unsigned* bar = b.bar;
        __builtin_amdgcn_s_waitcnt(0);
        unsigned nloc = b.st[0], nx = b.st[1];
        if (nloc == 0u) { xcd_barrier_complete(bar, b.x, nloc, nx); b.st[0] = nloc; b.st[1] = nx; }
        const unsigned old = xb_add(&bar[XB_XSUB(b.x)], 1u);
        const unsigned gen = old / nloc;
        if (old + 1u == (gen + 1u) * nloc) {
            __builtin_amdgcn_fence(__ATOMIC_RELEASE, "agent");
            asm volatile("s_waitcnt vmcnt(0)" ::: "memory");
            const unsigned og = xb_add(&bar[XB_TOP], 1u);
            const unsigned tg = og / nx;
            if (og + 1u == (tg + 1u) * nx) xb_add(&bar[XB_TOPGEN], 1u);
            else XB_SPIN(xb_ld(&bar[XB_TOPGEN]) == tg, bar);
            __builtin_amdgcn_fence(__ATOMIC_ACQUIRE, "agent");
            xb_add(&bar[XB_XGEN(b.x)], 1u);
            asm volatile("s_waitcnt vmcnt(0)" ::: "memory");
        } else {
            XB_SPIN(xb_ld(&bar[XB_XGEN(b.x)]) == gen, bar);
            __builtin_amdgcn_fence(__ATOMIC_ACQUIRE, "agent");
            asm volatile("s_waitcnt vmcnt(0)" ::: "memory");
        }
    }
    __syncthreads();
}

__global__ void __launch_bounds__(512, 2) fwd_megakernel(Params p0) {
    extern __shared__ __attribute__((aligned(16))) unsigned char lds_raw[];
    LAS unsigned char* lds = (LAS unsigned char*)lds_raw;
    if (threadIdx.x < 16) ((LAS unsigned*)(lds + LDS_CTL))[threadIdx.x] = 0u;
    __syncthreads();
    XcdBarrier xbar; xbar.bar = (unsigned*)(p0.ws + WS_BAR); xbar.x = 0; xbar.st = (volatile LAS unsigned*)(lds + LDS_CTL + 16);
    if (p0.ph_hi - p0.ph_lo > 1) xbar = xcd_barrier_post((unsigned*)(p0.ws + WS_BAR), (volatile LAS unsigned*)(lds + LDS_CTL + 16));
    for (int ph = p0.ph_lo; ph < p0.ph_hi; ++ph) {
#if defined(__HIP_DEVICE_COMPILE__)
        const __attribute__((address_space(4))) Params* pp = (const __attribute__((address_space(4))) Params*)__builtin_amdgcn_kernarg_segment_ptr();
        asm volatile("" : "+s"(pp));
        const Params p = *pp;
        int G = gridDim.x, bid = blockIdx.x; asm volatile("" : "+s"(G), "+s"(bid));
#else
        const Params p = p0; int G = 0, bid = 0;
#endif
        unsigned char* ws = p.ws;
        float* mod = (float*)(ws + WS_MOD);
        if (ph == 9) continue;
        for (int rep = 0; rep < (((DUPMASK >> ph) & 1) ? 2 : 1); ++rep)
        if (HAS(0) && ph == 0) {
            phase_prep(p, lds, rep == 0);
        } else if (HAS(1) && (ph == 1 || ph == 4 || ph == 9)) {
            const float* sl = ph == 1 ? p.x : p.out; const float* scx = p.ctx;
            const int nrows = ph == 9 ? NLAT : MR, midx = ph == 1 ? 0 : (ph == 4 ? 3 : 6);
            phase_rows<0>(sl, scx, nrows, p.g_norm + (ph == 1 ? 0 : (ph == 4 ? 1 : 2)) * DM, mod, midx, (bf16_t*)(ws + WS_H), nullptr, ph == 4 ? (const float*)(ws + WS_PART) : nullptr);
        } else if (HAS(2) && (ph == 2 || ph == 10)) {
            pg8::Gemm g{(const bf16_t*)(ws + WS_H), (const bf16_t*)(ws + (ph == 2 ? WS_WUP1 : WS_WUP2)), ph == 2 ? MR : NLAT, NUP, DM, DM};
            pg8::StaticOrder S; S.init(g.M, g.N, G, bid);
            EpiSwiglu E{(bf16_t*)(ws + WS_HID), ph == 10 ? (const float*)(ws + WS_RSS) : nullptr, (const bf16_t*)(ws + WS_SW3)};
            pg8::gemm_phase<EpiSwiglu>(lds, g, S, E);
            if (ph == 2) { const int busy = S.nwg % G; if (busy != 0 && bid >= busy) prep_weights(p, lds, 1, bid - busy, G - busy); else if (busy == 0) prep_weights(p, lds, 1, bid, G); }
        } else if (HAS(3) && (ph == 3 || ph == 8 || ph == 11)) {
            const bf16_t* gA = (const bf16_t*)(ws + (ph == 8 ? WS_ATT : WS_HID));
            const bf16_t* gB = (const bf16_t*)(ws + (ph == 3 ? WS_WDN1 : (ph == 8 ? WS_WOUT : WS_WDN2)));
            const int gK = ph == 8 ? DM : DFF;
            const pg8::Gemm g{gA, gB, NLAT, DM, gK, gK};
            pg8::StaticOrder S; S.init(g.M, g.N, G, bid);
            EpiResid E{p.x, p.out, ws, p.g_norm, ph};
            pg8::gemm_phase<EpiResid>(lds, g, S, E);
            if (ph == 3) {
                pg8::Gemm g2{(const bf16_t*)(ws + WS_HID), (const bf16_t*)(ws + WS_WDN1), NCTX, DM, DFF / 4, DFF};
                pg8::StaticOrder S2; S2.init(NCTX, DM, G, bid, 64, 4);
                EpiPartial E2{(float*)(ws + WS_PART)};
                pg8::gemm_phase<EpiPartial>(lds, g2, S2, E2);
            }
        } else if (HAS(5) && ph == 5) {
            pg8::Gemm g{(const bf16_t*)(ws + WS_H), (const bf16_t*)(ws + WS_WIN), MR, PWP, DM, DM};
            pg8::StaticOrder S; S.init(g.M, g.N, G, bid);
            EpiWin E{(bf16_t*)(ws + WS_Q), (bf16_t*)(ws + WS_K), (bf16_t*)(ws + WS_V), (bf16_t*)(ws + WS_MQK), (bf16_t*)(ws + WS_MV), (bf16_t*)(ws + WS_MO), (float*)(ws + WS_GT),
                     p.q_gain, p.k_gain, p.gate_b, (const float*)(ws + WS_ROPE), (LAS float*)(lds + LDS_RED)};
            pg8::gemm_phase<EpiWin>(lds, g, S, E);
            { const int busy = S.nwg % G; if (busy != 0 && bid >= busy) prep_weights(p, lds, 2, bid - busy, G - busy); else if (busy == 0) prep_weights(p, lds, 2, bid, G); }
        } else if (HAS(6) && ph == 6) {
#if !defined(NO_MLSTM)
            for (int s = bid; s < 128 && rep == 0; s += G) mlstm_stream(p, lds, s);
#endif
#if !defined(NO_ATTN)
            {
                int* ctr = (int*)(ws + WS_CTR) + rep * 8;
                for (int qi = 0; qi < 8; ++qi) {
                    const int bq = (bid + qi) & 7;
                    for (;;) {
                        __syncthreads();
                        if (otid() == 0) { int v = __hip_atomic_load(ctr + bq, __ATOMIC_RELAXED, __HIP_MEMORY_SCOPE_AGENT); if (v < 64) v = atomicAdd(ctr + bq, 1); *(LAS int*)(lds + LDS_CTL) = v; }
                        __syncthreads();
                        const int u = *(LAS int*)(lds + LDS_CTL);
                        if (u >= 64) break;
                        attn_unit(p, lds_raw, bq * 64 + u);
                    }
                }
            }
#endif
        } else if (HAS(7) && ph == 7) {
            phase_combine(p);
            phase_shiftw(mod, 6, (const bf16_t*)(ws + WS_WUP2), NUP, (bf16_t*)(ws + WS_SW3));
        } else if (HAS(12) && ph == 12) {
            phase_rows<1>(p.out, nullptr, NLAT, p.g_final, nullptr, 0, nullptr, p.out, nullptr);
        }
        if (ph + 1 < p0.ph_hi) {
            if (p0.ph_hi > 1000) cg::this_grid().sync(); else xcd_barrier(xbar);
        }
    }
}

extern "C" void kernel_launch(void* const* d_in, const int* in_sizes, int n_in, void* d_out, int out_size, void* d_ws, size_t ws_size, hipStream_t stream) {
    static int grid = 0;
    if (grid == 0) {
        if (n_in != 20 || out_size != NLAT * DM || ws_size < WS_END) { fprintf(stderr, "kernel_launch: unexpected shapes (n_in %d out %d ws %zu need %zu)\n", n_in, out_size, ws_size, (size_t)WS_END); grid = -1; return; }
        int dev = 0, cus = 0, per_cu = 0;
        hipGetDevice(&dev); hipDeviceGetAttribute(&cus, hipDeviceAttributeMultiprocessorCount, dev);
        if (hipFuncSetAttribute((const void*)fwd_megakernel, hipFuncAttributeMaxDynamicSharedMemorySize, LDS_BYTES) != hipSuccess) { fprintf(stderr, "kernel_launch: hipFuncSetAttribute failed\n"); grid = -1; return; }
        hipOccupancyMaxActiveBlocksPerMultiprocessor(&per_cu, (const void*)fwd_megakernel, 512, LDS_BYTES);
        if (per_cu < 1) { fprintf(stderr, "kernel_launch: occupancy query says %d blocks per CU\n", per_cu); per_cu = 1; }
        (void)hipGetLastError();
        grid = cus * 1;
    }
    if (grid < 0) return;
    (void)hipMemsetAsync((char*)d_ws + WS_MOD, 0, (size_t)(WS_ROPE - WS_MOD), stream);
    Params p{};
    p.x = (const float*)d_in[0]; p.c = (const float*)d_in[1]; p.ctx = (const float*)d_in[2]; p.c_ctx = (const float*)d_in[3]; p.w_mod = (const float*)d_in[4]; p.b_mod = (const float*)d_in[5];
    p.g_norm = (const float*)d_in[6]; p.w_up1 = (const float*)d_in[7]; p.w_dn1 = (const float*)d_in[8]; p.w_up2 = (const float*)d_in[9]; p.w_dn2 = (const float*)d_in[10]; p.w_in = (const float*)d_in[11];
    p.q_gain = (const float*)d_in[12]; p.k_gain = (const float*)d_in[13]; p.conv_w = (const float*)d_in[14]; p.conv_b = (const float*)d_in[15]; p.gate_b = (const float*)d_in[16]; p.m_gain = (const float*)d_in[17];
    p.w_out = (const float*)d_in[18]; p.g_final = (const float*)d_in[19]; p.out = (float*)d_out; p.ws = (unsigned char*)d_ws;
#if MK_MULTI
    for (int ph = 0; ph < NPH; ++ph) { p.ph_lo = ph; p.ph_hi = ph + 1; hipLaunchKernelGGL(fwd_megakernel, dim3(grid), dim3(512), LDS_BYTES, stream, p); }
#else
    p.ph_lo = 0; p.ph_hi = NPH;
    void* args[] = {&p};
    hipError_t e = hipLaunchCooperativeKernel((const void*)fwd_megakernel, dim3(grid), dim3(512), args, LDS_BYTES, stream);
    if (e != hipSuccess) fprintf(stderr, "cooperative launch failed: %s (grid %d)\n", hipGetErrorString(e), grid);
#endif
}
```

Before: 3.428 ms.

## Unfuse final-FFN RMSNorm from residual epilogue and add separate gate-projection phase

Removes the fused path in which the output-projection residual epilogue computed row sums of squares and a pre-scaled bf16 activation, and drops the shift-folded SwiGLU weight correction. The standalone norm phase 9 is re-enabled instead. Gate logits are now produced by a new small MFMA phase after the mixer norm rather than inside the mixer-input GEMM. That GEMM now covers latent rows plus an extra list of context tiles, and weight preparation is moved earlier. The aim is simpler epilogues with lower register pressure, at the cost of an extra full pass over the latent activations and an extra phase.

```diff
diff --git a/kernel.hip b/kernel.hip
--- a/kernel.hip
+++ b/kernel.hip
@@ -34,10 +34,8 @@
 constexpr size_t WS_MOD = 0;
 constexpr size_t WS_CTR = WS_MOD + (size_t)9 * MODW * 4;
 constexpr size_t WS_BAR = WS_CTR + 256;
-constexpr size_t WS_RSS = al256(WS_BAR + 3456 * 4);
-constexpr size_t WS_ROPE = WS_RSS + (size_t)NLAT * 4;
-constexpr size_t WS_SW3 = al256(WS_ROPE + 4096 * 4);
-constexpr size_t WS_WUP1 = WS_SW3 + (size_t)8 * NUP * 4;
+constexpr size_t WS_ROPE = al256(WS_BAR + 3456 * 4);
+constexpr size_t WS_WUP1 = al256(WS_ROPE + 4096 * 4);
 constexpr size_t WS_WDN1 = WS_WUP1 + (size_t)NUP * DM * 2;
 constexpr size_t WS_WIN = WS_WDN1 + (size_t)DM * DFF * 2;
 constexpr size_t WS_WOUT = WS_WIN + (size_t)PWP * DM * 2;
@@ -51,11 +49,11 @@
 constexpr size_t WS_MQK = WS_V + (size_t)NB * SKV * 256 * 2;
 constexpr size_t WS_MV = WS_MQK + (size_t)MR * 2048 * 2;
 constexpr size_t WS_MO = WS_MV + (size_t)MR * 1024 * 2;
-constexpr size_t WS_GT = WS_MO + (size_t)NLAT * 1024 * 2;
-constexpr size_t WS_PROJ_END = WS_GT + (size_t)MR * 32 * 4;
+constexpr size_t WS_PROJ_END = WS_MO + (size_t)NLAT * 1024 * 2;
 constexpr size_t WS_ATT = WS_HID + (size_t)MR * DFF * 2;
 constexpr size_t WS_PART = WS_ATT;
 constexpr size_t WS_XC = WS_ATT + (size_t)NLAT * 2048 * 2;
+constexpr size_t WS_GT = WS_XC;
 constexpr size_t WS_END = WS_XC + (size_t)NCTX * DM * 4;
 static_assert(WS_PROJ_END <= WS_ATT, "projection outputs must fit in the hidden buffer");
 
@@ -89,10 +87,13 @@
 struct Gemm { const bf16_t* A; const bf16_t* Bt; int M, N, K, ld; };
 struct StaticOrder {
     int nM, nN, nwg, G, c, pm0, nNr;
-    __device__ void init(int M, int N, int G_, int c_, int pm0_ = 0, int ksplit = 1) { nM = M / BM; nNr = N / BM; nN = nNr * ksplit; nwg = nM * nN; G = G_; c = c_; pm0 = pm0_; }
+    int n1, x_pm0, x_nm, x_pn0;
+    __device__ void init(int M, int N, int G_, int c_, int pm0_ = 0, int ksplit = 1) { nM = M / BM; nNr = N / BM; nN = nNr * ksplit; nwg = nM * nN; G = G_; c = c_; pm0 = pm0_; n1 = nwg; x_pm0 = 0; x_nm = 1; x_pn0 = 0; }
+    __device__ void extra(int pm0_, int nm, int pn0, int npn) { x_pm0 = pm0_; x_nm = nm; x_pn0 = pn0; nwg = n1 + nm * npn; }
     __device__ bool next(int i, Unit& u) const {
         const long L = (long)i * G + c; if (L >= nwg) return false;
         int wgid = (int)L; { const int q = nwg / NXCD, r = nwg % NXCD, xcd = wgid % NXCD, off = wgid / NXCD; wgid = (xcd < r ? xcd * (q + 1) : r * (q + 1) + (xcd - r) * q) + off; }
+        if (wgid >= n1) { const int e = wgid - n1; u.pm = x_pm0 + e % x_nm; u.pn = x_pn0 + e / x_nm; u.ks = 0; return true; }
         const int nig = WGM * nN, gid = wgid / nig, fm = gid * WGM, gsz = (nM - fm) < WGM ? (nM - fm) : WGM;
         u.pm = pm0 + fm + ((wgid % nig) % gsz); const int pe = (wgid % nig) / gsz; u.pn = pe % nNr; u.ks = pe / nNr; return true;
     }
@@ -136,7 +137,6 @@
 #pragma unroll
                 for (int n = 0; n < 2; ++n) acc[a][b][m][n] = (f32x4){0.f, 0.f, 0.f, 0.f};
     bf16x8 At[4][2], B0[2][2], B1[2][2];
-    typename Epi::Pre pre;
     const char* cA = (const char*)g.A + (size_t)cur.pm * tstep + cur.ks * ksB; const char* cB = (const char*)g.Bt + (size_t)cur.pn * tstep + cur.ks * ksB;
     PG8_STAGE(PG8_SB(0, 0), cB, voffB); PG8_STAGE(PG8_SA(0, 0), cA, voffA); PG8_STAGE(PG8_SB(0, 1), cB + hstep, voffB); PG8_STAGE(PG8_SA(0, 1), cA + hstep, voffA);
     if (wr == 1) PG8_BAR;
@@ -148,7 +148,6 @@
         const char* nA = has_next ? (const char*)g.A + (size_t)nxt.pm * tstep + nxt.ks * ksB : cA; const char* nB = has_next ? (const char*)g.Bt + (size_t)nxt.pn * tstep + nxt.ks * ksB : cB;
         for (int t = 0; t < nt; t += 2) {
             const bool last = (t == nt - 2);
-            if (last) E.prefetch(pre, cur, wr, wc, fr, fq);
             const char* a1 = cA + (size_t)(t + 1) * kstep;
             const char* a2 = last ? nA : cA + (size_t)(t + 2) * kstep; const char* b2 = last ? nB : cB + (size_t)(t + 2) * kstep;
             const char* a3 = a2 + kstep; const char* b3 = b2 + kstep;
@@ -169,7 +168,7 @@
             PG8_STAGE(PG8_SB(1, 1), b3 + hstep, voffB);
             PG8_WAIT_V(6); PG8_BAR; PG8_MMA(1, 1, At, B1); PG8_BAR;
         }
-        E(acc, cur, wr, wc, fr, fq, pre);
+        E(acc, cur, wr, wc, fr, fq);
         if (!has_next) break;
 #pragma unroll
         for (int a = 0; a < 2; ++a)
@@ -199,35 +198,15 @@
 
 struct EpiSwiglu {
     static constexpr bool PERM = true;
-    bf16_t* H; const float* rss; const bf16_t* sW;
-    struct Pre { float rq[8]; u32x2 sa[2], sb[2]; };
-    __device__ __forceinline__ void prefetch(Pre& q, const pg8::Unit& u, int wr, int wc, int fr, int fq) const {
-#pragma unroll
-        for (int n = 0; n < 2; ++n) { q.sa[n] = (u32x2){0u, 0u}; q.sb[n] = q.sa[n]; }
-#pragma unroll
-        for (int i = 0; i < 8; ++i) q.rq[i] = 0.f;
-        if (rss != nullptr) { const bf16_t* bp = sW + (size_t)(u.pm >> 3) * NUP + u.pn * 256 + wc * 32 + 8 * fq; const float* rp = rss + u.pm * 256 + wr * 64 + fr;
-#pragma unroll
-            for (int n = 0; n < 2; ++n) { q.sa[n] = *(const u32x2*)(bp + 4 * n); q.sb[n] = *(const u32x2*)(bp + 128 + 4 * n); }
-#pragma unroll
-            for (int i = 0; i < 8; ++i) q.rq[i] = rp[(i >> 2) * 128 + (i & 3) * 16]; }
-    }
-    __device__ __forceinline__ void operator()(const f32x4 (&acc)[2][2][4][2], const pg8::Unit& u, int wr, int wc, int fr, int fq, const Pre& q) const {
+    bf16_t* H;
+    __device__ __forceinline__ void operator()(const f32x4 (&acc)[2][2][4][2], const pg8::Unit& u, int wr, int wc, int fr, int fq) const {
         const int row0 = u.pm * 256 + wr * 64 + fr, col0 = u.pn * 128 + wc * 32 + 8 * fq;
-        const bool fx = rss != nullptr;
-        f32x4 sa[2], sb[2];
-#pragma unroll
-        for (int n = 0; n < 2; ++n) {
-            sa[n] = (f32x4){__uint_as_float(q.sa[n].x << 16), __uint_as_float(q.sa[n].x & 0xffff0000u), __uint_as_float(q.sa[n].y << 16), __uint_as_float(q.sa[n].y & 0xffff0000u)};
-            sb[n] = (f32x4){__uint_as_float(q.sb[n].x << 16), __uint_as_float(q.sb[n].x & 0xffff0000u), __uint_as_float(q.sb[n].y << 16), __uint_as_float(q.sb[n].y & 0xffff0000u)}; }
 #pragma unroll
         for (int ai = 0; ai < 2; ++ai)
 #pragma unroll
             for (int m = 0; m < 4; ++m) {
-                const int row = row0 + ai * 128 + m * 16;
-                bf16_t* rowp = H + (size_t)row * DFF + col0;
-                const float rs = fx ? rsqrtf(q.rq[ai * 4 + m] * (1.0f / DM) + RMS_EPS) : 1.0f;
-                const f32x4 a0 = acc[ai][0][m][0] * rs + sa[0], a1 = acc[ai][0][m][1] * rs + sa[1], b0 = acc[ai][1][m][0] * rs + sb[0], b1 = acc[ai][1][m][1] * rs + sb[1];
+                bf16_t* rowp = H + (size_t)(row0 + ai * 128 + m * 16) * DFF + col0;
+                const f32x4 a0 = acc[ai][0][m][0], a1 = acc[ai][0][m][1], b0 = acc[ai][1][m][0], b1 = acc[ai][1][m][1];
                 float v[8];
 #pragma unroll
                 for (int j = 0; j < 4; ++j) { v[j] = silu_f(a0[j]) * b0[j]; v[4 + j] = silu_f(a1[j]) * b1[j]; }
@@ -238,47 +217,33 @@
 };
 struct EpiResid {
     static constexpr bool PERM = false;
-    struct Pre {}; __device__ __forceinline__ void prefetch(Pre&, const pg8::Unit&, int, int, int, int) const {}
-    const float* x_in; float* out_l; unsigned char* wsb; const float* gnorm; int ph;
-    __device__ __forceinline__ void operator()(const f32x4 (&acc)[2][2][4][2], const pg8::Unit& u, int wr, int wc, int fr, int fq, const Pre&) const {
-        const float* resid_l = ph == 3 ? x_in : out_l; const float* resid_c = nullptr; float* out_c = nullptr;
-        const float* mod = (const float*)(wsb + WS_MOD); const int gidx = ph == 3 ? 2 : (ph == 8 ? 5 : 8); const float coef = ph == 8 ? 1.0f : 0.5f;
-        bf16_t* xb = ph == 8 ? (bf16_t*)(wsb + WS_H) : nullptr; float* rss = (float*)(wsb + WS_RSS); const float* gn = gnorm + 2 * DM; const int sidx = 7;
+    const float* resid_l; const float* resid_c; float* out_l; float* out_c; const float* mod; int gidx; float coef;
+    __device__ __forceinline__ void operator()(const f32x4 (&acc)[2][2][4][2], const pg8::Unit& u, int wr, int wc, int fr, int fq) const {
         const bool isctx = u.pm >= 64; const int b = isctx ? 8 : (u.pm >> 3);
         const int row0 = (isctx ? (u.pm - 64) : u.pm) * 256 + wr * 64 + fr, col0 = u.pn * 256 + wc * 32 + 4 * fq;
         const float* gp = mod + (size_t)(b * NMOD + gidx) * DM + col0;
         const float* rb = isctx ? resid_c : resid_l; float* ob = isctx ? out_c : out_l;
-        const bool doxb = xb != nullptr;
-        f32x4 gv[2][2], gm[2][2];
+        f32x4 gv[2][2];
 #pragma unroll
         for (int bj = 0; bj < 2; ++bj)
 #pragma unroll
-            for (int n = 0; n < 2; ++n) { gv[bj][n] = *(const f32x4*)(gp + bj * 128 + n * 16) * coef; gm[bj][n] = (f32x4){0.f, 0.f, 0.f, 0.f}; }
-        if (doxb) { const float* sp = mod + (size_t)(b * NMOD + sidx) * DM + col0;
-#pragma unroll
-            for (int bj = 0; bj < 2; ++bj)
-#pragma unroll
-                for (int n = 0; n < 2; ++n) gm[bj][n] = *(const f32x4*)(gn + col0 + bj * 128 + n * 16) * (*(const f32x4*)(sp + bj * 128 + n * 16) + 1.0f); }
+            for (int n = 0; n < 2; ++n) gv[bj][n] = *(const f32x4*)(gp + bj * 128 + n * 16) * coef;
 #pragma unroll
         for (int ai = 0; ai < 2; ++ai)
 #pragma unroll
             for (int m = 0; m < 4; ++m) {
                 const size_t o = (size_t)(row0 + ai * 128 + m * 16) * DM + col0;
-                float ss = 0.f;
 #pragma unroll
                 for (int bj = 0; bj < 2; ++bj)
 #pragma unroll
-                    for (int n = 0; n < 2; ++n) { const f32x4 r = *(const f32x4*)(rb + o + bj * 128 + n * 16); const f32x4 v = r + gv[bj][n] * acc[ai][bj][m][n]; *(f32x4*)(ob + o + bj * 128 + n * 16) = v;
-                        if (doxb) { ss += v[0] * v[0] + v[1] * v[1] + v[2] * v[2] + v[3] * v[3]; const f32x4 y = v * gm[bj][n]; u32x2 w; w.x = cvt_pk_bf16(y[0], y[1]); w.y = cvt_pk_bf16(y[2], y[3]); *(u32x2*)(xb + o + bj * 128 + n * 16) = w; } }
-                if (doxb) { ss += __shfl_xor(ss, 16); ss += __shfl_xor(ss, 32); if (fq == 0) atomicAdd(rss + row0 + ai * 128 + m * 16, ss); }
+                    for (int n = 0; n < 2; ++n) { const f32x4 r = *(const f32x4*)(rb + o + bj * 128 + n * 16); *(f32x4*)(ob + o + bj * 128 + n * 16) = r + gv[bj][n] * acc[ai][bj][m][n]; }
             }
     }
 };
 struct EpiPartial {
     static constexpr bool PERM = false;
     float* P;
-    struct Pre {}; __device__ __forceinline__ void prefetch(Pre&, const pg8::Unit&, int, int, int, int) const {}
-    __device__ __forceinline__ void operator()(const f32x4 (&acc)[2][2][4][2], const pg8::Unit& u, int wr, int wc, int fr, int fq, const Pre&) const {
+    __device__ __forceinline__ void operator()(const f32x4 (&acc)[2][2][4][2], const pg8::Unit& u, int wr, int wc, int fr, int fq) const {
         const int row0 = (u.pm - 64) * 256 + wr * 64 + fr, col0 = u.pn * 256 + wc * 32 + 4 * fq;
         float* ob = P + (size_t)u.ks * NCTX * DM;
 #pragma unroll
@@ -303,8 +268,7 @@
     static constexpr bool PERM = false;
     bf16_t *Q, *K, *V, *MQK, *MV, *MO; float* GT; const float *qg, *kg, *gb, *rope; LAS float* red;
     __device__ __forceinline__ void st4(bf16_t* p, f32x4 v) const { u32x2 w; w.x = cvt_pk_bf16(v[0], v[1]); w.y = cvt_pk_bf16(v[2], v[3]); *(u32x2*)p = w; }
-    struct Pre {}; __device__ __forceinline__ void prefetch(Pre&, const pg8::Unit&, int, int, int, int) const {}
-    __device__ __forceinline__ void operator()(const f32x4 (&acc)[2][2][4][2], const pg8::Unit& u, int wr, int wc, int fr, int fq, const Pre&) const {
+    __device__ __forceinline__ void operator()(const f32x4 (&acc)[2][2][4][2], const pg8::Unit& u, int wr, int wc, int fr, int fq) const {
         asm volatile("" : "+v"(fr), "+v"(fq));
         const int pn = u.pn; const bool isctx = u.pm >= 64;
         const int rt0 = wr * 64 + fr;
@@ -364,7 +328,7 @@
                             else if (cc < 32) {
                                 f32x4 t = v + *(const f32x4*)(gb + cc);
                                 if (fq >= 2) { t[0] = logsigmoid_f(t[0]); t[1] = logsigmoid_f(t[1]); t[2] = logsigmoid_f(t[2]); t[3] = logsigmoid_f(t[3]); }
-                                *(f32x4*)(GT + (size_t)gr * 32 + cc) = t;
+                                *(f32x4*)(GT + (size_t)MR * 32 + (size_t)gr * 32 + cc) = t;
                             }
                         }
                     __builtin_amdgcn_sched_barrier(0);
@@ -397,17 +361,16 @@
 __device__ __forceinline__ void prep_weights(const Params& p, LAS unsigned char* lds, int grp, int idx, int n) {
     LAS float* tl = (LAS float*)lds;
     constexpr int T_UP = (NUP / 256) * (DM / 64), T_DN = (DM / 256) * (DFF / 64), T_IN = (PWP / 256) * (DM / 64), T_OUT = (DM / 256) * (DM / 64);
-    const int tot = grp == 0 ? T_UP : (grp == 1 ? T_DN + T_IN + T_OUT : T_UP + T_DN);
+    const int tot = grp == 1 ? T_IN + T_OUT : T_UP + T_DN;
     for (int t = idx; t < tot; t += n) {
         int q = t;
         if (grp == 1) {
-            if (q < T_DN) { prep_tile<0>(p.w_dn1, DM, (bf16_t*)(p.ws + WS_WDN1), DFF, q % (DM / 256), q / (DM / 256), tl); continue; } q -= T_DN;
             if (q < T_IN) { prep_tile<2>(p.w_in, PW, (bf16_t*)(p.ws + WS_WIN), DM, q % (PWP / 256), q / (PWP / 256), tl); continue; } q -= T_IN;
             prep_tile<0>(p.w_out, DM, (bf16_t*)(p.ws + WS_WOUT), DM, q % (DM / 256), q / (DM / 256), tl);
         } else {
-            const float* wu = grp == 0 ? p.w_up1 : p.w_up2;
+            const float* wu = grp == 0 ? p.w_up1 : p.w_up2; const float* wd = grp == 0 ? p.w_dn1 : p.w_dn2;
             if (q < T_UP) { prep_tile<1>(wu, NUP, (bf16_t*)(p.ws + (grp == 0 ? WS_WUP1 : WS_WUP2)), DM, q % (NUP / 256), q / (NUP / 256), tl); continue; } q -= T_UP;
-            prep_tile<0>(p.w_dn2, DM, (bf16_t*)(p.ws + WS_WDN2), DFF, q % (DM / 256), q / (DM / 256), tl);
+            prep_tile<0>(wd, DM, (bf16_t*)(p.ws + (grp == 0 ? WS_WDN1 : WS_WDN2)), DFF, q % (DM / 256), q / (DM / 256), tl);
         }
     }
 }
@@ -488,6 +451,44 @@
                 }
             }
         }
+    }
+}
+
+__device__ __forceinline__ f32x4 mfma16g(bf16x8 a, bf16x8 b, f32x4 c) { return __builtin_amdgcn_mfma_f32_16x16x32_bf16(a, b, c, 0, 0, 0); }
+__device__ __forceinline__ void phase_gates(const Params& p, unsigned char* ws, LAS unsigned char* lds) {
+    const int tid = otid(), wave = tid >> 6, lane = tid & 63, fr = lane & 15, fq = lane >> 4;
+    const bf16_t* H = (const bf16_t*)(ws + WS_H); const bf16_t* Wg = (const bf16_t*)(ws + WS_WIN) + (size_t)5632 * DM; float* GT = (float*)(ws + WS_GT);
+    asm volatile("s_waitcnt vmcnt(0)" ::: "memory"); __syncthreads();
+    const int stride = gridDim.x * 8, nit = (MR + stride - 1) / stride, nloc = nit * 8;
+    f32x4 acc[5][2];
+#pragma unroll
+    for (int mt = 0; mt < 5; ++mt) { acc[mt][0] = (f32x4){0.f, 0.f, 0.f, 0.f}; acc[mt][1] = acc[mt][0]; }
+    size_t aoffs[5]; bool ok[5];
+#pragma unroll
+    for (int mt = 0; mt < 5; ++mt) { const int lid = mt * 16 + fr; const int row = blockIdx.x * 8 + (lid & 7) + (lid >> 3) * stride; ok[mt] = lid < nloc && row < MR; aoffs[mt] = (size_t)(ok[mt] ? row : 0) * DM; }
+    if (nloc <= 80) {
+#pragma unroll 2
+        for (int ks = 0; ks < 8; ++ks) {
+            const int k = wave * 256 + ks * 32 + fq * 8;
+            const bf16x8 b0 = *(const bf16x8*)(Wg + (size_t)fr * DM + k), b1 = *(const bf16x8*)(Wg + (size_t)(16 + fr) * DM + k);
+#pragma unroll
+            for (int mt = 0; mt < 5; ++mt) { bf16x8 a = *(const bf16x8*)(H + aoffs[mt] + k); if (!ok[mt]) a = (bf16x8){0, 0, 0, 0, 0, 0, 0, 0};
+                acc[mt][0] = mfma16g(a, b0, acc[mt][0]); acc[mt][1] = mfma16g(a, b1, acc[mt][1]); }
+        }
+        LAS f32x4* part = (LAS f32x4*)lds;
+#pragma unroll
+        for (int mt = 0; mt < 5; ++mt) { part[((wave * 5 + mt) * 2 + 0) * 64 + lane] = acc[mt][0]; part[((wave * 5 + mt) * 2 + 1) * 64 + lane] = acc[mt][1]; }
+        __syncthreads();
+        LAS float* pf = (LAS float*)lds;
+        for (int o = tid; o < 80 * 32; o += 512) {
+            const int rl = o >> 5, col = o & 31, mt = rl >> 4, rr = rl & 15, ln = (rr >> 2) * 16 + (col & 15), j = rr & 3, nt = col >> 4;
+            float sum = 0.f;
+#pragma unroll
+            for (int w = 0; w < 8; ++w) sum += pf[((((w * 5 + mt) * 2 + nt) * 64 + ln) << 2) + j];
+            const int row = blockIdx.x * 8 + (rl & 7) + (rl >> 3) * stride;
+            if (rl < nloc && row < MR) { float v = sum + p.gate_b[col]; if ((col >> 3) & 1) v = logsigmoid_f(v); GT[(size_t)row * 32 + col] = v; }
+        }
+        __syncthreads();
     }
 }
 
@@ -673,7 +674,6 @@
             const float w0 = __shfl(wgt, i0), w1 = __shfl(wgt, i1);
 #pragma unroll
             for (int qk = 0; qk < 2; ++qk) {
-                if (qk == 0 && !lat) continue;
                 float y0[8], y1[8];
 #pragma unroll
                 for (int e = 0; e < 8; ++e) { y0[e] = cbv[qk * 128 + cg8 + e]; y1[e] = y0[e]; }
@@ -773,33 +773,6 @@
         for (int e = 0; e < 8; ++e) y[e] = x[e] * rs * (e < 4 ? g0[e] : g1[e - 4]) * bf2f((unsigned short)mo[e]);
         u32x4 wv; wv.x = cvt_pk_bf16(y[0], y[1]); wv.y = cvt_pk_bf16(y[2], y[3]); wv.z = cvt_pk_bf16(y[4], y[5]); wv.w = cvt_pk_bf16(y[6], y[7]);
         *(u32x4*)(AT + (size_t)r * 2048 + 1024 + c8) = wv;
-    }
-}
-
-__device__ __forceinline__ void phase_shiftw(const float* mod, int sidx, const bf16_t* Bt, int nslots, bf16_t* sW) {
-    const int wave = otid() >> 6, lane = otid() & 63;
-    const int per = (nslots + gridDim.x - 1) / gridDim.x, s0 = blockIdx.x * per;
-    for (int i0 = wave; i0 < per; i0 += 24) {
-        bf16x8 rv[3][4];
-#pragma unroll
-        for (int j = 0; j < 3; ++j) { const int sl = s0 + i0 + 8 * j; const bool ok = (i0 + 8 * j < per) && sl < nslots;
-#pragma unroll
-            for (int q = 0; q < 4; ++q) rv[j][q] = ok ? *(const bf16x8*)(Bt + (size_t)sl * DM + (q * 64 + lane) * 8) : (bf16x8){0, 0, 0, 0, 0, 0, 0, 0}; }
-        for (int b = 0; b < 8; ++b) {
-            const float* sh = mod + (size_t)(b * NMOD + sidx) * DM;
-            float a[3] = {0.f, 0.f, 0.f};
-#pragma unroll
-            for (int q = 0; q < 4; ++q) { const f32x4 sA = *(const f32x4*)(sh + (q * 64 + lane) * 8), sB = *(const f32x4*)(sh + (q * 64 + lane) * 8 + 4);
-#pragma unroll
-                for (int j = 0; j < 3; ++j)
-#pragma unroll
-                    for (int e = 0; e < 8; ++e) a[j] += bf2f((unsigned short)rv[j][q][e]) * (e < 4 ? sA[e] : sB[e - 4]); }
-#pragma unroll
-            for (int j = 0; j < 3; ++j) {
-#pragma unroll
-                for (int o = 32; o >= 1; o >>= 1) a[j] += __shfl_xor(a[j], o);
-                const int sl = s0 + i0 + 8 * j; if (lane == 0 && (i0 + 8 * j < per) && sl < nslots) sW[(size_t)b * nslots + sl] = (bf16_t)(cvt_pk_bf16(a[j], 0.f) & 0xffffu); }
-        }
     }
 }
 
@@ -882,7 +855,6 @@
 #endif
         unsigned char* ws = p.ws;
         float* mod = (float*)(ws + WS_MOD);
-        if (ph == 9) continue;
         for (int rep = 0; rep < (((DUPMASK >> ph) & 1) ? 2 : 1); ++rep)
         if (HAS(0) && ph == 0) {
             phase_prep(p, lds, rep == 0);
@@ -890,19 +862,21 @@
             const float* sl = ph == 1 ? p.x : p.out; const float* scx = p.ctx;
             const int nrows = ph == 9 ? NLAT : MR, midx = ph == 1 ? 0 : (ph == 4 ? 3 : 6);
             phase_rows<0>(sl, scx, nrows, p.g_norm + (ph == 1 ? 0 : (ph == 4 ? 1 : 2)) * DM, mod, midx, (bf16_t*)(ws + WS_H), nullptr, ph == 4 ? (const float*)(ws + WS_PART) : nullptr);
+            if (ph == 4) phase_gates(p, ws, lds);
         } else if (HAS(2) && (ph == 2 || ph == 10)) {
             pg8::Gemm g{(const bf16_t*)(ws + WS_H), (const bf16_t*)(ws + (ph == 2 ? WS_WUP1 : WS_WUP2)), ph == 2 ? MR : NLAT, NUP, DM, DM};
             pg8::StaticOrder S; S.init(g.M, g.N, G, bid);
-            EpiSwiglu E{(bf16_t*)(ws + WS_HID), ph == 10 ? (const float*)(ws + WS_RSS) : nullptr, (const bf16_t*)(ws + WS_SW3)};
+            EpiSwiglu E{(bf16_t*)(ws + WS_HID)};
             pg8::gemm_phase<EpiSwiglu>(lds, g, S, E);
-            if (ph == 2) { const int busy = S.nwg % G; if (busy != 0 && bid >= busy) prep_weights(p, lds, 1, bid - busy, G - busy); else if (busy == 0) prep_weights(p, lds, 1, bid, G); }
+            if (ph == 2) { const int busy = S.nwg % G; const int i0 = busy != 0 ? bid - busy : bid, nn = busy != 0 ? G - busy : G;
+                if (i0 >= 0) { prep_weights(p, lds, 1, i0, nn); prep_weights(p, lds, 2, i0, nn); } }
         } else if (HAS(3) && (ph == 3 || ph == 8 || ph == 11)) {
-            const bf16_t* gA = (const bf16_t*)(ws + (ph == 8 ? WS_ATT : WS_HID));
-            const bf16_t* gB = (const bf16_t*)(ws + (ph == 3 ? WS_WDN1 : (ph == 8 ? WS_WOUT : WS_WDN2)));
-            const int gK = ph == 8 ? DM : DFF;
-            const pg8::Gemm g{gA, gB, NLAT, DM, gK, gK};
+            pg8::Gemm g;
+            if (ph == 3) g = pg8::Gemm{(const bf16_t*)(ws + WS_HID), (const bf16_t*)(ws + WS_WDN1), NLAT, DM, DFF, DFF};
+            else if (ph == 8) g = pg8::Gemm{(const bf16_t*)(ws + WS_ATT), (const bf16_t*)(ws + WS_WOUT), NLAT, DM, DM, DM};
+            else g = pg8::Gemm{(const bf16_t*)(ws + WS_HID), (const bf16_t*)(ws + WS_WDN2), NLAT, DM, DFF, DFF};
             pg8::StaticOrder S; S.init(g.M, g.N, G, bid);
-            EpiResid E{p.x, p.out, ws, p.g_norm, ph};
+            EpiResid E{ph == 3 ? p.x : p.out, p.ctx, p.out, nullptr, mod, ph == 3 ? 2 : (ph == 8 ? 5 : 8), ph == 8 ? 1.0f : 0.5f};
             pg8::gemm_phase<EpiResid>(lds, g, S, E);
             if (ph == 3) {
                 pg8::Gemm g2{(const bf16_t*)(ws + WS_HID), (const bf16_t*)(ws + WS_WDN1), NCTX, DM, DFF / 4, DFF};
@@ -911,12 +885,11 @@
                 pg8::gemm_phase<EpiPartial>(lds, g2, S2, E2);
             }
         } else if (HAS(5) && ph == 5) {
-            pg8::Gemm g{(const bf16_t*)(ws + WS_H), (const bf16_t*)(ws + WS_WIN), MR, PWP, DM, DM};
-            pg8::StaticOrder S; S.init(g.M, g.N, G, bid);
+            pg8::Gemm g{(const bf16_t*)(ws + WS_H), (const bf16_t*)(ws + WS_WIN), NLAT, 5632, DM, DM};
+            pg8::StaticOrder S; S.init(g.M, g.N, G, bid); S.extra(64, 8, 4, 14);
             EpiWin E{(bf16_t*)(ws + WS_Q), (bf16_t*)(ws + WS_K), (bf16_t*)(ws + WS_V), (bf16_t*)(ws + WS_MQK), (bf16_t*)(ws + WS_MV), (bf16_t*)(ws + WS_MO), (float*)(ws + WS_GT),
                      p.q_gain, p.k_gain, p.gate_b, (const float*)(ws + WS_ROPE), (LAS float*)(lds + LDS_RED)};
             pg8::gemm_phase<EpiWin>(lds, g, S, E);
-            { const int busy = S.nwg % G; if (busy != 0 && bid >= busy) prep_weights(p, lds, 2, bid - busy, G - busy); else if (busy == 0) prep_weights(p, lds, 2, bid, G); }
         } else if (HAS(6) && ph == 6) {
 #if !defined(NO_MLSTM)
             for (int s = bid; s < 128 && rep == 0; s += G) mlstm_stream(p, lds, s);
@@ -939,7 +912,6 @@
 #endif
         } else if (HAS(7) && ph == 7) {
             phase_combine(p);
-            phase_shiftw(mod, 6, (const bf16_t*)(ws + WS_WUP2), NUP, (bf16_t*)(ws + WS_SW3));
         } else if (HAS(12) && ph == 12) {
             phase_rows<1>(p.out, nullptr, NLAT, p.g_final, nullptr, 0, nullptr, p.out, nullptr);
         }
```

New measurement: 3.430 ms, median of 2. No clear change (+0.1%).
